# Performance work log

Measured on AMD Instinct MI355X. Metric: run time of the kernel, lower is better.

The kernel has to match this reference:

```python
"""Hybrid parallel-head-group backbone for a flow-matching generator over latent tokens.

Two trunk layers; each layer = adaLN-modulated RMSNorm -> ONE combined input projection whose
columns are split among three parallel head groups (multi-head latent attention with a
decoupled 2-D axial rotary key, FNet-style 2-D Fourier mixing, short gated depthwise conv),
per-group RMSNorm, concatenation, ONE output projection, gated residual; then an adaLN-modulated
gated ConvFFN (depthwise width-3 conv on the gate branch). Context tokens form an un-noised
prefix processed by the same weights, modulated by c_ctx, reading only context tokens.

Inputs : x (BATCH, SEQ, D_MODEL), c (BATCH, D_MODEL), ctx (BATCH, CTX_LEN, D_MODEL), c_ctx (D_MODEL,)
         plus per-layer parameters stacked on a leading DEPTH axis.
Output : latent stream (BATCH, SEQ, D_MODEL).
"""
import jax, jax.numpy as jnp
from jax import lax

D_MODEL = 1024
BATCH = 8
SEQ = 2048
DEPTH = 2

CTX_LEN = 256
GRID_W = 64
MLA_HEADS = 4
QK_NOPE = 128
QK_ROPE = 64
V_DIM = 128
Q_LORA = 384
KV_LORA = 256
MLA_W = MLA_HEADS * V_DIM
FNET_GROUPS = 4
FNET_W = 256
CONV_W = 256
D_MIX = MLA_W + FNET_W + CONV_W
MLA_IN = Q_LORA + KV_LORA + QK_ROPE
D_IN = MLA_IN + FNET_W + 3 * CONV_W
D_FF = 2816
ROPE_THETA = 10000.0
Q_BLOCK = 128
EPS = 1e-6
SM_SCALE = (QK_NOPE + QK_ROPE) ** -0.5


def rmsnorm(x, g):
    xf = x.astype(jnp.float32)
    y = xf * lax.rsqrt(jnp.mean(xf * xf, axis=-1, keepdims=True) + EPS)
    return (y * g.astype(jnp.float32)).astype(x.dtype)


def modulate(h, shift, scale):
    return h * (1 + scale) + shift


def dwconv3(x, w, b):
    xp = jnp.pad(x, ((0, 0), (1, 1), (0, 0)))
    return xp[:, :-2] * w[0] + xp[:, 1:-1] * w[1] + xp[:, 2:] * w[2] + b


def axial_rope_tables(n_tokens):
    rows = n_tokens // GRID_W
    r = jnp.repeat(jnp.arange(rows), GRID_W).astype(jnp.float32)
    cidx = jnp.tile(jnp.arange(GRID_W), rows).astype(jnp.float32)
    half = QK_ROPE // 2
    inv = ROPE_THETA ** (-jnp.arange(0, half, 2, dtype=jnp.float32) / half)
    ang = jnp.stack([r[:, None] * inv, cidx[:, None] * inv], axis=1)
    return jnp.cos(ang), jnp.sin(ang)


def apply_axial_rope(x, cos, sin):
    shp = x.shape
    xf = x.astype(jnp.float32).reshape(shp[:-1] + (2, 2, QK_ROPE // 4))
    x1, x2 = xf[..., 0, :], xf[..., 1, :]
    out = jnp.stack([x1 * cos - x2 * sin, x1 * sin + x2 * cos], axis=-2)
    return out.reshape(shp).astype(x.dtype)


def mla_project(p, w_uq, q_norm_g, w_ukv, kv_norm_g, rope):
    cq = rmsnorm(p[..., :Q_LORA], q_norm_g)
    ckv = rmsnorm(p[..., Q_LORA:Q_LORA + KV_LORA], kv_norm_g)
    k_rope = p[..., Q_LORA + KV_LORA:]
    q = jnp.einsum('blr,rhd->blhd', cq, w_uq)
    kv = jnp.einsum('blr,rhd->blhd', ckv, w_ukv)
    q_nope, q_rope = q[..., :QK_NOPE], q[..., QK_NOPE:]
    k_nope, v = kv[..., :QK_NOPE], kv[..., QK_NOPE:]
    if rope is not None:
        cos, sin = rope
        q_rope = apply_axial_rope(q_rope, cos[:, None], sin[:, None])
        k_rope = apply_axial_rope(k_rope, cos, sin)
    return q_nope, q_rope, k_nope, k_rope, v


def mla_attend(q_n, q_r, k_n, k_r, v):
    s = (jnp.einsum('bqhd,bkhd->bhqk', q_n, k_n)
         + jnp.einsum('bqhr,bkr->bhqk', q_r, k_r)).astype(jnp.float32) * SM_SCALE
    p = jax.nn.softmax(s, axis=-1).astype(v.dtype)
    return jnp.einsum('bhqk,bkhd->bqhd', p, v)


def mla_attend_blocked(q_n, q_r, k_n, k_r, v):
    B, L, H, _ = q_n.shape
    nb = L // Q_BLOCK
    qn_b = jnp.moveaxis(q_n.reshape(B, nb, Q_BLOCK, H, QK_NOPE), 1, 0)
    qr_b = jnp.moveaxis(q_r.reshape(B, nb, Q_BLOCK, H, QK_ROPE), 1, 0)
    out = lax.map(lambda qs: mla_attend(qs[0], qs[1], k_n, k_r, v), (qn_b, qr_b))
    return jnp.moveaxis(out, 0, 1).reshape(B, L, H * V_DIM)


def fourier_mix(u):
    B, L, _ = u.shape
    ug = u.astype(jnp.float32).reshape(B, L, FNET_GROUPS, FNET_W // FNET_GROUPS)
    y = jnp.fft.fft2(ug, axes=(1, 3), norm='ortho').real
    return y.reshape(B, L, FNET_W).astype(u.dtype)


def short_gated_conv(p, w, b):
    bg, cg, xv = p[..., :CONV_W], p[..., CONV_W:2 * CONV_W], p[..., 2 * CONV_W:]
    return bg * dwconv3(cg * xv, w, b)


def merge_groups(att, p_rest, sconv_w, sconv_b, out_norm_g, w_out):
    y_f = fourier_mix(p_rest[..., :FNET_W])
    y_c = short_gated_conv(p_rest[..., FNET_W:], sconv_w, sconv_b)
    y = jnp.concatenate([rmsnorm(att, out_norm_g[:MLA_W]),
                         rmsnorm(y_f, out_norm_g[MLA_W:MLA_W + FNET_W]),
                         rmsnorm(y_c, out_norm_g[MLA_W + FNET_W:])], axis=-1)
    return y @ w_out


def conv_ffn(x, shift, scale, g, w_up, cw, cb, w_down):
    h = modulate(rmsnorm(x, g), shift, scale)
    u = h @ w_up
    gate = dwconv3(u[..., :D_FF], cw, cb)
    return (jax.nn.silu(gate) * u[..., D_FF:]) @ w_down


def setup_inputs(seed: int = 0) -> dict:
    key = jax.random.key(seed)
    ks = jax.random.split(key, 24)
    f32 = jnp.float32
    nrm = lambda k, shp, s: jax.random.normal(k, shp, f32) * s
    L = DEPTH
    return {
        "x": nrm(ks[0], (BATCH, SEQ, D_MODEL), 1.0),
        "c": nrm(ks[1], (BATCH, D_MODEL), 1.0),
        "ctx": nrm(ks[2], (BATCH, CTX_LEN, D_MODEL), 1.0),
        "c_ctx": nrm(ks[3], (D_MODEL,), 1.0),
        "ada_w": nrm(ks[4], (L, D_MODEL, 6 * D_MODEL), D_MODEL ** -0.5),
        "ada_b": nrm(ks[5], (L, 6 * D_MODEL), 0.02),
        "norm1_g": 1.0 + nrm(ks[6], (L, D_MODEL), 0.02),
        "w_in": nrm(ks[7], (L, D_MODEL, D_IN), D_MODEL ** -0.5),
        "q_norm_g": 1.0 + nrm(ks[8], (L, Q_LORA), 0.02),
        "kv_norm_g": 1.0 + nrm(ks[9], (L, KV_LORA), 0.02),
        "w_uq": nrm(ks[10], (L, Q_LORA, MLA_HEADS, QK_NOPE + QK_ROPE), Q_LORA ** -0.5),
        "w_ukv": nrm(ks[11], (L, KV_LORA, MLA_HEADS, QK_NOPE + V_DIM), KV_LORA ** -0.5),
        "sconv_w": nrm(ks[12], (L, 3, CONV_W), 3 ** -0.5),
        "sconv_b": nrm(ks[13], (L, CONV_W), 0.02),
        "out_norm_g": 1.0 + nrm(ks[14], (L, D_MIX), 0.02),
        "w_out": nrm(ks[15], (L, D_MIX, D_MODEL), D_MIX ** -0.5),
        "norm2_g": 1.0 + nrm(ks[16], (L, D_MODEL), 0.02),
        "w_up": nrm(ks[17], (L, D_MODEL, 2 * D_FF), D_MODEL ** -0.5),
        "ffconv_w": nrm(ks[18], (L, 3, D_FF), 3 ** -0.5),
        "ffconv_b": nrm(ks[19], (L, D_FF), 0.02),
        "w_down": nrm(ks[20], (L, D_FF, D_MODEL), D_FF ** -0.5),
        "final_g": 1.0 + nrm(ks[21], (D_MODEL,), 0.02),
    }


def reference(x, c, ctx, c_ctx, ada_w, ada_b, norm1_g, w_in, q_norm_g, kv_norm_g, w_uq, w_ukv,
              sconv_w, sconv_b, out_norm_g, w_out, norm2_g, w_up, ffconv_w, ffconv_b, w_down,
              final_g):
    B, S, _ = x.shape
    rope = axial_rope_tables(S)
    x_lat, x_ctx = x, ctx
    for l in range(DEPTH):
        last = l == DEPTH - 1
        mod_l = (jax.nn.silu(c) @ ada_w[l] + ada_b[l])[:, None, :]
        mod_c = (jax.nn.silu(c_ctx) @ ada_w[l] + ada_b[l])[None, None, :]
        sh1, sc1, ga1, sh2, sc2, ga2 = jnp.split(mod_l, 6, axis=-1)
        csh1, csc1, cga1, csh2, csc2, cga2 = jnp.split(mod_c, 6, axis=-1)

        p_lat = modulate(rmsnorm(x_lat, norm1_g[l]), sh1, sc1) @ w_in[l]
        p_ctx = modulate(rmsnorm(x_ctx, norm1_g[l]), csh1, csc1) @ w_in[l]
        ql_n, ql_r, kl_n, kl_r, vl = mla_project(p_lat[..., :MLA_IN], w_uq[l], q_norm_g[l],
                                                 w_ukv[l], kv_norm_g[l], rope)
        qc_n, qc_r, kc_n, kc_r, vc = mla_project(p_ctx[..., :MLA_IN], w_uq[l], q_norm_g[l],
                                                 w_ukv[l], kv_norm_g[l], None)
        k_n = jnp.concatenate([kc_n, kl_n], axis=1)
        k_r = jnp.concatenate([kc_r, kl_r], axis=1)
        v = jnp.concatenate([vc, vl], axis=1)
        att_lat = mla_attend_blocked(ql_n, ql_r, k_n, k_r, v)
        y_lat = merge_groups(att_lat, p_lat[..., MLA_IN:], sconv_w[l], sconv_b[l],
                             out_norm_g[l], w_out[l])
        x_lat_new = x_lat + ga1 * y_lat
        if not last:
            att_ctx = mla_attend(qc_n, qc_r, kc_n, kc_r, vc).reshape(B, -1, MLA_W)
            y_ctx = merge_groups(att_ctx, p_ctx[..., MLA_IN:], sconv_w[l], sconv_b[l],
                                 out_norm_g[l], w_out[l])
            x_ctx = x_ctx + cga1 * y_ctx
        x_lat = x_lat_new

        x_lat = x_lat + ga2 * conv_ffn(x_lat, sh2, sc2, norm2_g[l], w_up[l], ffconv_w[l],
                                       ffconv_b[l], w_down[l])
        if not last:
            x_ctx = x_ctx + cga2 * conv_ffn(x_ctx, csh2, csc2, norm2_g[l], w_up[l], ffconv_w[l],
                                            ffconv_b[l], w_down[l])
    return rmsnorm(x_lat, final_g)
```

## Files before the change

kernel.hip:

```cpp
#include <hip/hip_runtime.h>
#include <hip/hip_bf16.h>
#include <cstdio>
#include <cstdint>
#include <cmath>
namespace pg8 {
#define PG8_LAS __attribute__((address_space(3)))
typedef unsigned short bf16_t;
typedef short bf16x8 __attribute__((ext_vector_type(8)));
typedef float f32x4 __attribute__((ext_vector_type(4)));
typedef float f32x2 __attribute__((ext_vector_type(2)));
typedef unsigned u32x4 __attribute__((ext_vector_type(4)));
typedef unsigned u32x2 __attribute__((ext_vector_type(2)));
constexpr int BM = 256, BK = 64, HALF = 128, HTB = HALF * BK * 2  , STAGE_BYTES = 8 * HTB, NXCD = 8, WGM = 8;

__host__ __device__ __forceinline__ int lds_byte(int r, int c) { const int st = (r >> 4) * 2 + (c >> 5), rr = r & 15, cc = c & 31, ob = rr * 64 + cc * 2; return st * 1024 + (ob ^ (((ob >> 9) & 1) << 5)); }
__host__ __device__ __forceinline__ void stage_rc(int b, int& R, int& C) { const int st = b / 1024, sb = b % 1024, swz = sb ^ (((sb >> 9) & 1) << 5); R = (st >> 1) * 16 + swz / 64; C = (st & 1) * 32 + (swz % 64) / 2; }
__host__ __device__ __forceinline__ int perm32(int rho) { const int n = rho >> 4, i = rho & 15; return 8 * (i >> 2) + 4 * n + (i & 3); }

struct Unit { int pm, pn, arow, kofs, nt; };
struct Gemm { const bf16_t* A; const bf16_t* Bt; int nM, nN, K, lda; };

struct StaticOrder {
    int nM, nN, nwg, G, c, ntk;
    __device__ __forceinline__ void init(int nM_, int nN_, int G_, int c_, int K_) { nM = nM_; nN = nN_; nwg = nM * nN; G = G_; c = c_; ntk = K_ / BK; }
    __device__ __forceinline__ bool next_mn(int i, int& pm, int& pn) const {
        const long L = (long)i * G + c; if (L >= nwg) return false;
        int wgid = (int)L; { const int q = nwg / NXCD, r = nwg % NXCD, xcd = wgid % NXCD, off = wgid / NXCD; wgid = (xcd < r ? xcd * (q + 1) : r * (q + 1) + (xcd - r) * q) + off; }
        const int nig = WGM * nN, gid = wgid / nig, fm = gid * WGM, gsz = (nM - fm) < WGM ? (nM - fm) : WGM;
        pm = fm + ((wgid % nig) % gsz); pn = (wgid % nig) / gsz; return true;
    }
    typedef Unit UnitT;
    __device__ __forceinline__ bool next(int i, Unit& u) const { if (!next_mn(i, u.pm, u.pn)) return false; u.arow = u.pm * BM; u.kofs = 0; u.nt = ntk; return true; }
};

__device__ __forceinline__ unsigned cvt_pk_bf16(float lo, float hi) { unsigned r; asm volatile("v_cvt_pk_bf16_f32 %0, %1, %2" : "=v"(r) : "v"(lo), "v"(hi)); return r; }

template <class Epi, class Sched>
__device__ __forceinline__ void gemm_phase(PG8_LAS unsigned char* lds, const Gemm g, const Sched& S, const Epi& E) {
    int tid = threadIdx.x; asm volatile("" : "+v"(tid));
    const int wid = __builtin_amdgcn_readfirstlane(tid >> 6), lane = tid & 63, wr = wid >> 2, wc = wid & 3, fr = lane & 15, fq = lane >> 4;
    const int K = g.K, lda = g.lda;
    unsigned voffA[2], voffB[2];
#pragma unroll
    for (int i = 0; i < 2; ++i) { int R, C; stage_rc(tid * 16 + i * 8192, R, C); const int Rb = Epi::PERM ? ((R & ~31) + perm32(R & 31)) : R;
        voffA[i] = (unsigned)(R * lda + C) * 2u; voffB[i] = (unsigned)(Rb * K + C) * 2u; }
    const size_t kstep = (size_t)(BK * 2);
    const size_t hstepA = (size_t)HALF * lda * 2, hstepB = (size_t)HALF * K * 2;
    const size_t tstepB = 2 * hstepB;
    const unsigned ldsw = (unsigned)wid * 1024u;
    const int aoff = lds_byte(wr * 64 + fr, fq * 8), boff = lds_byte(wc * 32 + fr, fq * 8);
#define PG8_SA(b, h) (((b) * 2 + (h)) * HTB)
#define PG8_SB(b, h) ((4 + (b) * 2 + (h)) * HTB)
#define PG8_STAGE(bufoff, gbase, voff) do { _Pragma("unroll") for (int _i = 0; _i < 2; ++_i) \
        __builtin_amdgcn_global_load_lds((const unsigned*)((const char*)(gbase) + (voff)[_i]), (PG8_LAS unsigned*)(lds + (bufoff) + ldsw + _i * 8192), 16, 0, 0); } while (0)
#define PG8_LDA(dst, b, h) do { _Pragma("unroll") for (int m = 0; m < 4; ++m) _Pragma("unroll") for (int k = 0; k < 2; ++k) dst[m][k] = *(const PG8_LAS bf16x8*)(lds + PG8_SA(b, h) + aoff + m * 2048 + k * 1024); } while (0)
#define PG8_LDB(dst, b, h) do { _Pragma("unroll") for (int n = 0; n < 2; ++n) _Pragma("unroll") for (int k = 0; k < 2; ++k) dst[n][k] = *(const PG8_LAS bf16x8*)(lds + PG8_SB(b, h) + boff + n * 2048 + k * 1024); } while (0)
#define PG8_MMA(ai, bj, At, Bt) do { __builtin_amdgcn_s_setprio(1); _Pragma("unroll") for (int m = 0; m < 4; ++m) _Pragma("unroll") for (int n = 0; n < 2; ++n) _Pragma("unroll") for (int k = 0; k < 2; ++k) \
        acc[ai][bj][m][n] = __builtin_amdgcn_mfma_f32_16x16x32_bf16(Bt[n][k], At[m][k], acc[ai][bj][m][n], 0, 0, 0); __builtin_amdgcn_s_setprio(0); } while (0)
#define PG8_WAIT_V(n) asm volatile("s_waitcnt vmcnt(" #n ")" ::: "memory")
#define PG8_WAIT_L(n) asm volatile("s_waitcnt lgkmcnt(" #n ")" ::: "memory")
#define PG8_BAR __builtin_amdgcn_s_barrier()
#define PG8_SCHED __builtin_amdgcn_sched_barrier(0)
    typename Sched::UnitT cur, nxt; int ui = 0;
    if (!S.next(0, cur)) return;
    f32x4 acc[2][2][4][2];
#pragma unroll
    for (int a = 0; a < 2; ++a)
#pragma unroll
        for (int b = 0; b < 2; ++b)
#pragma unroll
            for (int m = 0; m < 4; ++m)
#pragma unroll
                for (int n = 0; n < 2; ++n) acc[a][b][m][n] = (f32x4){0.f, 0.f, 0.f, 0.f};
    bf16x8 At[4][2], B0[2][2], B1[2][2];
    const char* cA = (const char*)g.A + (ptrdiff_t)cur.arow * (ptrdiff_t)(lda * 2) + cur.kofs * 2; const char* cB = (const char*)g.Bt + (size_t)cur.pn * tstepB + cur.kofs * 2;
    if constexpr (Epi::PREFETCH) E.prefetch(cur, wid, lane);
    PG8_STAGE(PG8_SB(0, 0), cB, voffB); PG8_STAGE(PG8_SB(0, 1), cB + hstepB, voffB); PG8_STAGE(PG8_SA(0, 0), cA, voffA); PG8_STAGE(PG8_SA(0, 1), cA + hstepA, voffA);
    if (wr == 1) PG8_BAR;
    PG8_WAIT_V(2); PG8_BAR;
    PG8_STAGE(PG8_SB(1, 0), cB + kstep, voffB); PG8_STAGE(PG8_SA(1, 0), cA + kstep, voffA); PG8_STAGE(PG8_SB(1, 1), cB + hstepB + kstep, voffB);
    PG8_WAIT_V(6); PG8_BAR;
    for (;;) {
        const bool has_next = S.next(ui + 1, nxt);
        const char* nA = has_next ? (const char*)g.A + (ptrdiff_t)nxt.arow * (ptrdiff_t)(lda * 2) + nxt.kofs * 2 : cA; const char* nB = has_next ? (const char*)g.Bt + (size_t)nxt.pn * tstepB + nxt.kofs * 2 : cB;
        const int nt = cur.nt;
        for (int t = 0; t < nt; t += 2) {
            const bool last = (t == nt - 2);
            const char* a1 = cA + (size_t)(t + 1) * kstep;
            const char* a2 = last ? nA : cA + (size_t)(t + 2) * kstep; const char* b2 = last ? nB : cB + (size_t)(t + 2) * kstep;
            const char* a3 = a2 + kstep; const char* b3 = b2 + kstep;
            PG8_LDB(B0, 0, 0); PG8_LDB(B1, 0, 1); PG8_SCHED; PG8_LDA(At, 0, 0); PG8_STAGE(PG8_SA(1, 1), a1 + hstepA, voffA);
            PG8_WAIT_V(8); PG8_WAIT_L(0); PG8_BAR; PG8_MMA(0, 0, At, B0); PG8_MMA(0, 1, At, B1); PG8_BAR; PG8_SCHED;
            PG8_LDA(At, 0, 1); PG8_STAGE(PG8_SB(0, 0), b2, voffB); PG8_STAGE(PG8_SB(0, 1), b2 + hstepB, voffB); PG8_STAGE(PG8_SA(0, 0), a2, voffA);
            PG8_WAIT_V(8); PG8_WAIT_L(0); PG8_BAR; PG8_MMA(1, 0, At, B0); PG8_MMA(1, 1, At, B1); PG8_BAR; PG8_SCHED;
            PG8_LDB(B0, 1, 0); PG8_LDB(B1, 1, 1); PG8_SCHED; PG8_LDA(At, 1, 0); PG8_STAGE(PG8_SA(0, 1), a2 + hstepA, voffA);
            PG8_WAIT_V(8); PG8_WAIT_L(0); PG8_BAR; PG8_MMA(0, 0, At, B0); PG8_MMA(0, 1, At, B1); PG8_BAR; PG8_SCHED;
            PG8_LDA(At, 1, 1); PG8_STAGE(PG8_SB(1, 0), b3, voffB); PG8_STAGE(PG8_SB(1, 1), b3 + hstepB, voffB); PG8_STAGE(PG8_SA(1, 0), a3, voffA);
            PG8_WAIT_V(8); PG8_WAIT_L(0); PG8_BAR; PG8_MMA(1, 0, At, B0); PG8_MMA(1, 1, At, B1); PG8_BAR; PG8_SCHED;
        }
        if (wr == 0) PG8_BAR;
        E(acc, cur, wr, wc, fr, fq);
        if (!has_next) break;
        if constexpr (Epi::PREFETCH) E.prefetch(nxt, wid, lane);
#pragma unroll
        for (int a = 0; a < 2; ++a)
#pragma unroll
            for (int b = 0; b < 2; ++b)
#pragma unroll
                for (int m = 0; m < 4; ++m)
#pragma unroll
                    for (int n = 0; n < 2; ++n) acc[a][b][m][n] = (f32x4){0.f, 0.f, 0.f, 0.f};
        cur = nxt; cA = nA; cB = nB; ++ui;
        if (wr == 1) PG8_BAR;
    }
    PG8_WAIT_V(0);
    PG8_BAR;
#undef PG8_SA
#undef PG8_SB
#undef PG8_STAGE
#undef PG8_LDA
#undef PG8_LDB
#undef PG8_MMA
#undef PG8_WAIT_V
#undef PG8_WAIT_L
#undef PG8_BAR
#undef PG8_SCHED
}
}
namespace pg8 {
constexpr float RMS_EPS = 1e-6f;
template <class T> __device__ __forceinline__ T gld(const void* base, unsigned boff) { return *(const T*)((const char*)base + boff); }
template <class T> __device__ __forceinline__ void gst(void* base, unsigned boff, T v) { *(T*)((char*)base + boff) = v; }
constexpr int EX_XF = 0, EX_XL = 512, EX_CW = 1024, EX_RS = 1536, EX_BL = 1792, EX_SSX = 2304, EX_FLOATS = 6400;
constexpr int MLAT_ = 16384;
__device__ __forceinline__ void dma_ssx(const float* ssx, int arow, PG8_LAS float* xb, int wid, int lane) {
#pragma unroll
    for (int i = 0; i < 2; ++i) { const int ch = 2 * wid + i;
        __builtin_amdgcn_global_load_lds((const unsigned*)((const char*)ssx + (ptrdiff_t)arow * 64 + ch * 1024 + lane * 16), (PG8_LAS unsigned*)(xb + EX_SSX + ch * 256), 16, 0, 0); }
}
__device__ __forceinline__ void rs_from_ssx(PG8_LAS float* xb, int t) {
    if (t < 256) { const PG8_LAS f32x4* p = (const PG8_LAS f32x4*)(xb + EX_SSX + t * 16); const f32x4 a = p[0], b = p[1], c = p[2], d = p[3];
        const float ss = (((a[0] + a[1]) + (a[2] + a[3])) + ((b[0] + b[1]) + (b[2] + b[3]))) + (((c[0] + c[1]) + (c[2] + c[3])) + ((d[0] + d[1]) + (d[2] + d[3])));
        xb[EX_RS + t] = __builtin_amdgcn_rsqf(ss * (1.0f / 1024.0f) + RMS_EPS); }
}

struct EpiWin {
    static constexpr bool PERM = true, PREFETCH = true;
    bf16_t* O; int ldc; float* ssq;
    const float* ssx; const float* pb;
    PG8_LAS float* xb;
    __device__ __forceinline__ void prefetch(const Unit& u, int wid, int lane) const {
        if (ssx == nullptr) return;
        dma_ssx(ssx, u.arow, xb, wid, lane);
        if (wid == 0) __builtin_amdgcn_global_load_lds((const unsigned*)(pb + (u.pm < 64 ? (u.pm >> 3) : 8) * 2048 + u.pn * BM + lane * 4), (PG8_LAS unsigned*)(xb + EX_BL), 16, 0, 0);
    }
    __device__ __forceinline__ void operator()(const f32x4 (&acc)[2][2][4][2], const Unit& u, int wr, int wc, int fr_in, int fq_in) const {
        int t_ = threadIdx.x; asm volatile("" : "+v"(t_)); const int fr = t_ & 15, fq = (t_ >> 4) & 3; (void)fr_in; (void)fq_in;
        const int row0 = u.pm * BM + wr * 64 + fr; const int col0 = u.pn * BM + wc * 32 + 8 * fq; const int tc0 = wc * 32 + 8 * fq;
        const bool fused = ssx != nullptr;
        if (fused) { rs_from_ssx(xb, t_); asm volatile("s_waitcnt lgkmcnt(0)" ::: "memory"); __builtin_amdgcn_s_barrier(); asm volatile("" ::: "memory"); }
        f32x4 bv[2][2];
#pragma unroll
        for (int bj = 0; bj < 2; ++bj)
#pragma unroll
            for (int n = 0; n < 2; ++n) bv[bj][n] = fused ? *(const PG8_LAS f32x4*)(xb + EX_BL + tc0 + bj * HALF + 4 * n) : (f32x4){0.f, 0.f, 0.f, 0.f};
#pragma unroll
        for (int ai = 0; ai < 2; ++ai)
#pragma unroll
            for (int m = 0; m < 4; ++m) { const int tr = ai * HALF + wr * 64 + m * 16 + fr; const int row = u.pm * BM + tr; const unsigned ob = ((unsigned)row * (unsigned)ldc + (unsigned)col0) * 2u;
                const float rs = fused ? xb[EX_RS + tr] : 1.0f;
#pragma unroll
                for (int bj = 0; bj < 2; ++bj) { const f32x4 v0 = acc[ai][bj][m][0] * rs + bv[bj][0], v1 = acc[ai][bj][m][1] * rs + bv[bj][1];
                    u32x4 w; w.x = cvt_pk_bf16(v0[0], v0[1]); w.y = cvt_pk_bf16(v0[2], v0[3]); w.z = cvt_pk_bf16(v1[0], v1[1]); w.w = cvt_pk_bf16(v1[2], v1[3]);
                    gst<u32x4>(O, ob + bj * HALF * 2, w);
                    const int hf = 2 * u.pn + bj;
                    if (hf < 5) {
                        float s = (v0[0] * v0[0] + v0[1] * v0[1]) + (v0[2] * v0[2] + v0[3] * v0[3]) + (v1[0] * v1[0] + v1[1] * v1[1]) + (v1[2] * v1[2] + v1[3] * v1[3]);
                        s += __shfl_xor(s, 16); s += __shfl_xor(s, 32);
                        if (fq == 0) gst<float>(ssq, ((unsigned)row * 20u + hf * 4 + wc) * 4u, s);
                    } }
                if (m & 1) asm volatile("" ::: "memory"); }
        if (fused) { asm volatile("s_waitcnt lgkmcnt(0)" ::: "memory"); __builtin_amdgcn_s_barrier(); asm volatile("" ::: "memory"); }
        (void)row0;
    }
};

struct EpiFold {
    static constexpr bool PERM = true, PREFETCH = false;
    bf16_t* WinT; unsigned lstride;
    __device__ __forceinline__ void operator()(const f32x4 (&acc)[2][2][4][2], const Unit& u, int wr, int wc, int fr_in, int fq_in) const {
        int t_ = threadIdx.x; asm volatile("" : "+v"(t_)); const int fr = t_ & 15, fq = (t_ >> 4) & 3; (void)fr_in; (void)fq_in;
        bf16_t* O = WinT + (size_t)(u.pn >> 2) * lstride;
        const int row0 = 768 + u.pm * BM + wr * 64 + fr; const int col0 = (u.pn & 3) * BM + wc * 32 + 8 * fq;
#pragma unroll
        for (int ai = 0; ai < 2; ++ai)
#pragma unroll
            for (int m = 0; m < 4; ++m) { const unsigned ob = ((unsigned)(row0 + ai * HALF + m * 16) * 1024u + (unsigned)col0) * 2u;
#pragma unroll
                for (int bj = 0; bj < 2; ++bj) { const f32x4 v0 = acc[ai][bj][m][0], v1 = acc[ai][bj][m][1];
                    u32x4 w; w.x = cvt_pk_bf16(v0[0], v0[1]); w.y = cvt_pk_bf16(v0[2], v0[3]); w.z = cvt_pk_bf16(v1[0], v1[1]); w.w = cvt_pk_bf16(v1[2], v1[3]);
                    gst<u32x4>(O, ob + bj * HALF * 2, w); } }
    }
};

struct EpiQ {
    static constexpr bool PERM = false, PREFETCH = false;
    bf16_t* Q; const float* ssq; const float* ropec; const float* ropes;
    __device__ __forceinline__ void operator()(const f32x4 (&acc)[2][2][4][2], const Unit& u, int wr, int wc, int fr_in, int fq_in) const {
        int t_ = threadIdx.x; asm volatile("" : "+v"(t_)); const int fr = t_ & 15, fq = (t_ >> 4) & 3; (void)fr_in; (void)fq_in;
        const int row0 = u.pm * BM + wr * 64 + fr; const bool lat = u.pm < 64;
#pragma unroll
        for (int ai = 0; ai < 2; ++ai)
#pragma unroll
            for (int m = 0; m < 4; ++m) { const int row = row0 + ai * HALF + m * 16;
                const unsigned sb = ((unsigned)row * 20u + 3u * fq) * 4u; float ss = (gld<float>(ssq, sb) + gld<float>(ssq, sb + 4)) + gld<float>(ssq, sb + 8);
                ss += __shfl_xor(ss, 16); ss += __shfl_xor(ss, 32);
                const float rs = __builtin_amdgcn_rsqf(ss * (1.0f / 384.0f) + RMS_EPS);
                const int t = row & 2047;
#pragma unroll
                for (int bj = 0; bj < 2; ++bj) { const int gcol = u.pn * BM + bj * HALF + wc * 32;
                    const int w = gcol % 192; f32x4 x1 = acc[ai][bj][m][0] * rs, x2 = acc[ai][bj][m][1] * rs;
                    if (lat && w >= 128) { const int pos = (w >= 160) ? (t & 63) : (t >> 6);
                        const unsigned rb = (unsigned)(pos * 16 + 4 * fq) * 4u; const f32x4 c = gld<f32x4>(ropec, rb), s = gld<f32x4>(ropes, rb);
                        const f32x4 y1 = x1 * c - x2 * s, y2 = x1 * s + x2 * c; x1 = y1; x2 = y2; }
                    const unsigned qb = ((unsigned)row * 768u + (unsigned)(gcol + 4 * fq)) * 2u;
                    u32x2 a; a.x = cvt_pk_bf16(x1[0], x1[1]); a.y = cvt_pk_bf16(x1[2], x1[3]); gst<u32x2>(Q, qb, a);
                    u32x2 b; b.x = cvt_pk_bf16(x2[0], x2[1]); b.y = cvt_pk_bf16(x2[2], x2[3]); gst<u32x2>(Q, qb + 32, b); }
                if (m & 1) asm volatile("" ::: "memory"); }
    }
};

struct EpiKV {
    static constexpr bool PERM = true, PREFETCH = false;
    bf16_t* Kb; bf16_t* Vb; const float* ssq;
    __device__ __forceinline__ void operator()(const f32x4 (&acc)[2][2][4][2], const Unit& u, int wr, int wc, int fr_in, int fq_in) const {
        int t_ = threadIdx.x; asm volatile("" : "+v"(t_)); const int fr = t_ & 15, fq = (t_ >> 4) & 3; (void)fr_in; (void)fq_in;
        const int row0 = u.pm * BM + wr * 64 + fr; const int cw = wc * 32 + 8 * fq;
#pragma unroll
        for (int ai = 0; ai < 2; ++ai)
#pragma unroll
            for (int m = 0; m < 4; ++m) { const int row = row0 + ai * HALF + m * 16;
                const unsigned sb = ((unsigned)row * 20u + 12u + 2u * fq) * 4u; float ss = gld<float>(ssq, sb) + gld<float>(ssq, sb + 4);
                ss += __shfl_xor(ss, 16); ss += __shfl_xor(ss, 32);
                const float rs = __builtin_amdgcn_rsqf(ss * (1.0f / 256.0f) + RMS_EPS);
#pragma unroll
                for (int bj = 0; bj < 2; ++bj) { const f32x4 v0 = acc[ai][bj][m][0] * rs, v1 = acc[ai][bj][m][1] * rs;
                    u32x4 w; w.x = cvt_pk_bf16(v0[0], v0[1]); w.y = cvt_pk_bf16(v0[2], v0[3]); w.z = cvt_pk_bf16(v1[0], v1[1]); w.w = cvt_pk_bf16(v1[2], v1[3]);
                    if (bj == 0) gst<u32x4>(Kb, ((unsigned)row * 768u + (unsigned)(192 * u.pn + cw)) * 2u, w);
                    else gst<u32x4>(Vb, ((unsigned)row * 512u + (unsigned)(128 * u.pn + cw)) * 2u, w); }
                if (m & 1) asm volatile("" ::: "memory"); }
    }
};

struct EpiFnet {
    static constexpr bool PERM = true, PREFETCH = false;
    bf16_t* Y; int rowbase, seqlen; float scale; unsigned slice_stride;
    __device__ __forceinline__ void operator()(const f32x4 (&acc)[2][2][4][2], const Unit& u, int wr, int wc, int fr_in, int fq_in) const {
        int t_ = threadIdx.x; asm volatile("" : "+v"(t_)); const int fr = t_ & 15, fq = (t_ >> 4) & 3; (void)fr_in; (void)fq_in;
        const int k0 = u.pm * BM + wr * 64 + fr; const int cw = wc * 32 + 8 * fq;
        bf16_t* Yb = Y + (size_t)(u.kofs >> 10) * slice_stride;
#pragma unroll
        for (int ai = 0; ai < 2; ++ai)
#pragma unroll
            for (int m = 0; m < 4; ++m) { const int row = rowbase + u.pn * seqlen + k0 + ai * HALF + m * 16; const unsigned yb = ((unsigned)row * 256u + (unsigned)cw) * 2u;
#pragma unroll
                for (int bj = 0; bj < 2; ++bj) { const f32x4 v0 = acc[ai][bj][m][0] * scale, v1 = acc[ai][bj][m][1] * scale;
                    u32x4 w; w.x = cvt_pk_bf16(v0[0], v0[1]); w.y = cvt_pk_bf16(v0[2], v0[3]); w.z = cvt_pk_bf16(v1[0], v1[1]); w.w = cvt_pk_bf16(v1[2], v1[3]);
                    gst<u32x4>(Yb, yb + bj * HALF * 2, w); } }
    }
};

template <bool F32BASE> struct EpiRes {
    static constexpr bool PERM = true, PREFETCH = false;
    const float* base_lat; const float* base_ctx;
    bf16_t* X; const float* mod; int gofs;
    const float* png; const float* pscmod; int pscofs;
    const float* ng; const float* scmod; int scofs; float* ssx;
    float gmul;
    bf16_t* part;
    __device__ __forceinline__ void operator()(const f32x4 (&acc)[2][2][4][2], const Unit& u, int wr, int wc, int fr_in, int fq_in) const {
        int t_ = threadIdx.x; asm volatile("" : "+v"(t_)); const int fr = t_ & 15, fq = (t_ >> 4) & 3; (void)fr_in; (void)fq_in;
        if (part != nullptr && u.pm >= 64) {
            const int sl = u.kofs < 2304 ? u.kofs / 384 : 6 + (u.kofs - 2304) / 256;
            const int prow0 = (u.pm - 64) * BM + wr * 64 + fr; const int pcol0 = u.pn * BM + wc * 32 + 8 * fq; bf16_t* pb_ = part + (size_t)sl * (2048u * 1024u);
#pragma unroll
            for (int ai = 0; ai < 2; ++ai)
#pragma unroll
                for (int m = 0; m < 4; ++m) { const unsigned off = ((unsigned)(prow0 + ai * HALF + m * 16) * 1024u + (unsigned)pcol0) * 2u;
#pragma unroll
                    for (int bj = 0; bj < 2; ++bj) { const f32x4 v0 = acc[ai][bj][m][0], v1 = acc[ai][bj][m][1];
                        u32x4 w; w.x = cvt_pk_bf16(v0[0], v0[1]); w.y = cvt_pk_bf16(v0[2], v0[3]); w.z = cvt_pk_bf16(v1[0], v1[1]); w.w = cvt_pk_bf16(v1[2], v1[3]);
                        gst<u32x4>(pb_, off + (unsigned)(bj * HALF) * 2u, w); } }
            return;
        }
        const bool lat = u.pm < 64; const int r = lat ? (u.pm >> 3) : 8;
        constexpr bool f32base = F32BASE; const float* bf = lat ? base_lat : base_ctx;
        const float* gate = mod + r * 6144 + gofs;
        const int frow0 = (lat ? u.pm : u.pm - 64) * BM + wr * 64 + fr; const int col0 = u.pn * BM + wc * 32 + 8 * fq;
        const int grow0 = u.pm * BM + wr * 64 + fr;
        const bool scaled = ng != nullptr;
        float ss[8];
#pragma unroll
        for (int q = 0; q < 8; ++q) ss[q] = 0.f;
#pragma unroll
        for (int bj = 0; bj < 2; ++bj) {
            f32x4 gv[2], gs[2], gp[2];
#pragma unroll
            for (int n = 0; n < 2; ++n) { const unsigned cb = (unsigned)(col0 + bj * HALF + n * 4) * 4u; gv[n] = gld<f32x4>(gate, cb) * gmul;
                gs[n] = scaled ? gld<f32x4>(ng, cb) * (gld<f32x4>(scmod, (unsigned)(r * 6144 + scofs) * 4u + cb) + 1.0f) : (f32x4){1.f, 1.f, 1.f, 1.f};
                if constexpr (!f32base) { const f32x4 d = gld<f32x4>(png, cb) * (gld<f32x4>(pscmod, (unsigned)(r * 6144 + pscofs) * 4u + cb) + 1.0f);
                    gp[n] = (f32x4){__builtin_amdgcn_rcpf(d[0]), __builtin_amdgcn_rcpf(d[1]), __builtin_amdgcn_rcpf(d[2]), __builtin_amdgcn_rcpf(d[3])}; }
                else gp[n] = (f32x4){1.f, 1.f, 1.f, 1.f}; }
#pragma unroll
            for (int ai = 0; ai < 2; ++ai) {
                f32x4 x0[4], x1[4];
#pragma unroll
                for (int m = 0; m < 4; ++m) { const unsigned o2 = ((unsigned)(grow0 + ai * HALF + m * 16) * 1024u + (unsigned)(col0 + bj * HALF)) * 2u;
                    const unsigned fo = ((unsigned)(frow0 + ai * HALF + m * 16) * 1024u + (unsigned)(col0 + bj * HALF)) * 4u;
                    if constexpr (f32base) { x0[m] = gld<f32x4>(bf, fo); x1[m] = gld<f32x4>(bf, fo + 16u); }
                    else { const u32x4 bw = gld<u32x4>(X, o2); x0[m] = __builtin_bit_cast(f32x4, (u32x4){bw.x << 16, bw.x & 0xffff0000u, bw.y << 16, bw.y & 0xffff0000u});
                        x1[m] = __builtin_bit_cast(f32x4, (u32x4){bw.z << 16, bw.z & 0xffff0000u, bw.w << 16, bw.w & 0xffff0000u}); } }
                asm volatile("" ::: "memory");
#pragma unroll
                for (int m = 0; m < 4; ++m) { const unsigned o2 = ((unsigned)(grow0 + ai * HALF + m * 16) * 1024u + (unsigned)(col0 + bj * HALF)) * 2u;
                    f32x4 y0 = x0[m], y1 = x1[m];
                    if constexpr (!f32base) { y0 = y0 * gp[0]; y1 = y1 * gp[1]; }
                    y0 = y0 + gv[0] * acc[ai][bj][m][0]; y1 = y1 + gv[1] * acc[ai][bj][m][1];
                    ss[ai * 4 + m] += ((y0[0] * y0[0] + y0[1] * y0[1]) + (y0[2] * y0[2] + y0[3] * y0[3])) + ((y1[0] * y1[0] + y1[1] * y1[1]) + (y1[2] * y1[2] + y1[3] * y1[3]));
                    asm volatile("" : "+v"(ss[ai * 4 + m]));
                    const f32x4 h0 = y0 * gs[0], h1 = y1 * gs[1];
                    u32x4 hw; hw.x = cvt_pk_bf16(h0[0], h0[1]); hw.y = cvt_pk_bf16(h0[2], h0[3]); hw.z = cvt_pk_bf16(h1[0], h1[1]); hw.w = cvt_pk_bf16(h1[2], h1[3]);
                    gst<u32x4>(X, o2, hw); }
                asm volatile("" ::: "memory"); }
        }
        if (scaled) {
#pragma unroll
            for (int q = 0; q < 8; ++q) { float s = ss[q]; s += __shfl_xor(s, 16); s += __shfl_xor(s, 32);
                if (fq == 0) gst<float>(ssx, ((unsigned)(grow0 + (q >> 2) * HALF + (q & 3) * 16) * 16u + (unsigned)(4 * u.pn + wc)) * 4u, s); } }
    }
};

#ifndef DPP_UP
#define DPP_UP 0x121
#define DPP_DN 0x12F
#endif
struct UnitUp : Unit { int nrows; };
struct EpiUp {
    static constexpr bool PERM = true, PREFETCH = true;
    bf16_t* act; const float* cw; const float* cb; PG8_LAS float* xb;
    const float* ssx; const float* ub;
    __device__ __forceinline__ void prefetch(const UnitUp& u, int wid, int lane) const {
        dma_ssx(ssx, u.arow, xb, wid, lane);
        { const int arr = wid >> 1, half = wid & 1; const float* src = (arr < 3 ? cw + arr * 2816 : cb) + u.pn * HALF + half * 64 + lane;
          __builtin_amdgcn_global_load_lds((const unsigned*)src, (PG8_LAS unsigned*)(xb + EX_CW + arr * 128 + half * 64), 4, 0, 0); }
        if (wid < 2) { const int a0 = u.arow < 0 ? 0 : u.arow; const int b0 = a0 >= MLAT_ ? 8 : (a0 >> 11); const int bb_ = b0 + wid > 8 ? 8 : b0 + wid;
            __builtin_amdgcn_global_load_lds((const unsigned*)(ub + bb_ * 5632 + u.pn * BM + lane * 4), (PG8_LAS unsigned*)(xb + EX_BL + wid * 256), 16, 0, 0); }
    }
    __device__ __forceinline__ void operator()(f32x4 (&acc)[2][2][4][2], const UnitUp& u, int wr, int wc, int fr_in, int fq_in) const {
        int t_ = threadIdx.x; asm volatile("" : "+v"(t_)); const int fr = t_ & 15, fq = (t_ >> 4) & 3; (void)fr_in; (void)fq_in;
        const int lane = fq * 16 + fr;
        const int ccol = wc * 32 + 8 * fq;
        const int gc = u.pn * HALF + ccol;
        PG8_LAS float* CW = xb + EX_CW;
        rs_from_ssx(xb, t_);
        asm volatile("s_waitcnt lgkmcnt(0)" ::: "memory"); __builtin_amdgcn_s_barrier(); asm volatile("" ::: "memory");
        unsigned rowflags;
        { unsigned pmask = 0u;
          const int a0 = u.arow < 0 ? 0 : u.arow, e0 = u.arow + 255;
          const int seam = (a0 >= MLAT_) ? (1 << 30) : (((a0 >> 11) + 1) << 11);
          const bool straddle = e0 >= seam;
          const PG8_LAS float* bl = xb + EX_BL + ccol;
          const f32x4 ug0 = *(const PG8_LAS f32x4*)(bl), ug1 = *(const PG8_LAS f32x4*)(bl + 4), uv0 = *(const PG8_LAS f32x4*)(bl + HALF), uv1 = *(const PG8_LAS f32x4*)(bl + HALF + 4);
#pragma unroll
          for (int ai = 0; ai < 2; ++ai)
#pragma unroll
            for (int m = 0; m < 4; ++m) { const int tr = ai * HALF + wr * 64 + m * 16 + fr; const int g = u.arow + tr;
                const int pos = g < MLAT_ ? (g & 2047) : ((g - MLAT_) & 255); const int last = g < MLAT_ ? 2047 : 255;
                if (pos == 0) pmask |= 1u << (4 * ai + m); if (pos == last) pmask |= 256u << (4 * ai + m);
                const float rs = xb[EX_RS + tr];
                acc[ai][0][m][0] = acc[ai][0][m][0] * rs + ug0; acc[ai][0][m][1] = acc[ai][0][m][1] * rs + ug1;
                acc[ai][1][m][0] = acc[ai][1][m][0] * rs + uv0; acc[ai][1][m][1] = acc[ai][1][m][1] * rs + uv1; }
          if (straddle) {
              const f32x4 dg0 = *(const PG8_LAS f32x4*)(bl + 256) - ug0, dg1 = *(const PG8_LAS f32x4*)(bl + 260) - ug1, dv0 = *(const PG8_LAS f32x4*)(bl + 256 + HALF) - uv0, dv1 = *(const PG8_LAS f32x4*)(bl + 260 + HALF) - uv1;
#pragma unroll
              for (int ai = 0; ai < 2; ++ai)
#pragma unroll
                for (int m = 0; m < 4; ++m) { const int g = u.arow + ai * HALF + wr * 64 + m * 16 + fr; const float sel = (g >= seam) ? 1.0f : 0.0f;
                    acc[ai][0][m][0] += dg0 * sel; acc[ai][0][m][1] += dg1 * sel; acc[ai][1][m][0] += dv0 * sel; acc[ai][1][m][1] += dv1 * sel; } }
          rowflags = pmask; }
        PG8_LAS float* XF = xb + EX_XF; PG8_LAS float* XL = xb + EX_XL;
        const bool isF = (fr == 0), isL = (fr == 15);
#pragma unroll
        for (int ai = 0; ai < 2; ++ai) { const int blk = 2 * ai + wr;
            f32x4 s0, s1;
#pragma unroll
            for (int e = 0; e < 4; ++e) { s0[e] = isF ? acc[ai][0][0][0][e] : acc[ai][0][3][0][e]; s1[e] = isF ? acc[ai][0][0][1][e] : acc[ai][0][3][1][e]; }
            PG8_LAS float* dst = xb + (isF ? EX_XF : EX_XL) + blk * 128 + ccol;
            if (isF || isL) { *(PG8_LAS f32x4*)dst = s0; *(PG8_LAS f32x4*)(dst + 4) = s1; } }
        asm volatile("s_waitcnt lgkmcnt(0)" ::: "memory"); __builtin_amdgcn_s_barrier(); asm volatile("" ::: "memory");
        const int lup = (lane & 48) | ((lane - 1) & 15), ldn = (lane & 48) | ((lane + 1) & 15);
#pragma unroll
        for (int ai = 0; ai < 2; ++ai) { const int blk = 2 * ai + wr;
#pragma unroll
            for (int n = 0; n < 2; ++n) {
                const f32x4 w0 = *(const PG8_LAS f32x4*)(CW + ccol + 4 * n), w1 = *(const PG8_LAS f32x4*)(CW + 128 + ccol + 4 * n), w2 = *(const PG8_LAS f32x4*)(CW + 256 + ccol + 4 * n), bb = *(const PG8_LAS f32x4*)(CW + 384 + ccol + 4 * n);
                f32x4 xprev = (f32x4){0.f, 0.f, 0.f, 0.f}, xnext = (f32x4){0.f, 0.f, 0.f, 0.f};
                if (blk > 0) xprev = *(const PG8_LAS f32x4*)(XL + (blk - 1) * 128 + ccol + 4 * n);
                if (blk < 3) xnext = *(const PG8_LAS f32x4*)(XF + (blk + 1) * 128 + ccol + 4 * n);
#pragma unroll
                for (int e = 0; e < 4; ++e) {
                    float cur[4], up[4], dn[4];
#pragma unroll
                    for (int m = 0; m < 4; ++m) cur[m] = acc[ai][0][m][n][e];
#pragma unroll
                    for (int m = 0; m < 4; ++m) {
                        const float tu = isL ? (m > 0 ? cur[m > 0 ? m - 1 : 0] : xprev[e]) : cur[m];
                        const float td = isF ? (m < 3 ? cur[m < 3 ? m + 1 : 3] : xnext[e]) : cur[m];
                        up[m] = __shfl(tu, lup); dn[m] = __shfl(td, ldn); }
                    float rr[4];
#pragma unroll
                    for (int m = 0; m < 4; ++m) { const float upv = ((rowflags >> (4 * ai + m)) & 1u) ? 0.f : up[m], dnv = ((rowflags >> (8 + 4 * ai + m)) & 1u) ? 0.f : dn[m];
                        const float cv = w0[e] * upv + w1[e] * cur[m] + w2[e] * dnv + bb[e];
                        const float sg = cv * __builtin_amdgcn_rcpf(1.0f + __expf(-cv));
                        rr[m] = sg * acc[ai][1][m][n][e]; }
                    asm volatile("" : "+v"(rr[0]), "+v"(rr[1]), "+v"(rr[2]), "+v"(rr[3]));
#pragma unroll
                    for (int m = 0; m < 4; ++m) acc[ai][0][m][n][e] = rr[m];
                }
            }
#pragma unroll
            for (int m = 0; m < 4; ++m) { const int tr = ai * HALF + wr * 64 + m * 16 + fr; const int g = u.arow + tr;
                if (tr >= 1 && tr <= 254 && g < u.nrows) { const f32x4 v0 = acc[ai][0][m][0], v1 = acc[ai][0][m][1];
                    u32x4 w; w.x = cvt_pk_bf16(v0[0], v0[1]); w.y = cvt_pk_bf16(v0[2], v0[3]); w.z = cvt_pk_bf16(v1[0], v1[1]); w.w = cvt_pk_bf16(v1[2], v1[3]);
                    gst<u32x4>(act, ((unsigned)g * 2816u + (unsigned)gc) * 2u, w); } }
            asm volatile("" ::: "memory");
        }
        asm volatile("s_waitcnt lgkmcnt(0)" ::: "memory"); __builtin_amdgcn_s_barrier(); asm volatile("" ::: "memory");
    }
};
}
namespace att {
using bf16x8 = __attribute__((ext_vector_type(8))) short;
using s16x4  = __attribute__((ext_vector_type(4))) short;
using f32x16 = __attribute__((ext_vector_type(16))) float;
using u32x4  = __attribute__((ext_vector_type(4))) unsigned;
typedef unsigned short bf16_t;
constexpr int NW = 8, QBLK = 32, KVBLK = 64;
constexpr int LDQ = 768, LDK = 768, LDV = 512, LDO = 1024;
constexpr float SCALE = 0.07216878364870322f;
constexpr float THR = 8.f;
constexpr int SHM_V = KVBLK * 128 * 2, SHM_K = KVBLK * 192 * 2;
constexpr int OFF_V = 0, OFF_K = 2 * SHM_V, OFF_WS = 2 * SHM_V + 2 * SHM_K, OFF_QR = OFF_WS + NW * 64 * 4, SHM_ATTN = OFF_QR + NW * 4096;
#define KSWZ(row, colB) ((row) * 384 + ((colB) ^ (((row) & 7) << 4)))
#define SBAR() __builtin_amdgcn_sched_barrier(0)
__device__ __forceinline__ int crow(int r, int hi) { return (r & 3) + 8 * (r >> 2) + 4 * hi; }
__device__ __forceinline__ unsigned cvtpk(float lo, float hi) { unsigned r; asm volatile("v_cvt_pk_bf16_f32 %0, %1, %2" : "=v"(r) : "v"(lo), "v"(hi)); return r; }

__device__ __forceinline__ void partialSM(f32x16& p0, f32x16& p1, float& m_reg, float& mn, float& alpha) {
  constexpr float C = SCALE * 1.4426950408889634f;
  float pmax = p0[0];
#pragma unroll
  for (int r = 1; r < 16; ++r) pmax = fmaxf(pmax, p0[r]);
#pragma unroll
  for (int r = 0; r < 16; ++r) pmax = fmaxf(pmax, p1[r]);
  { auto rr = __builtin_amdgcn_permlane32_swap(__float_as_uint(pmax), __float_as_uint(pmax), false, false);
    pmax = fmaxf(__uint_as_float(rr[0]), __uint_as_float(rr[1])); }
  if (__builtin_expect(__all(pmax - m_reg <= THR / SCALE), 1)) { mn = m_reg; alpha = 1.f; }
  else { mn = fmaxf(m_reg, pmax); alpha = __builtin_amdgcn_exp2f((m_reg - mn) * C); m_reg = mn; }
  float mnC = -mn * C;
#pragma unroll
  for (int r = 0; r < 16; ++r) p0[r] = fmaf(p0[r], C, mnC);
#pragma unroll
  for (int r = 0; r < 16; ++r) p1[r] = fmaf(p1[r], C, mnC);
#pragma unroll
  for (int r = 0; r < 16; ++r) p0[r] = __builtin_amdgcn_exp2f(p0[r]);
}
__device__ __forceinline__ void finishSM(f32x16& p0, f32x16& p1, float alpha, float& l_reg, bf16x8& pa0, bf16x8& pa1, bf16x8& pa2, bf16x8& pa3) {
#pragma unroll
  for (int r = 0; r < 16; ++r) p1[r] = __builtin_amdgcn_exp2f(p1[r]);
  float ps = 0;
#pragma unroll
  for (int r = 0; r < 16; ++r) ps += p0[r];
#pragma unroll
  for (int r = 0; r < 16; ++r) ps += p1[r];
  { auto rr = __builtin_amdgcn_permlane32_swap(__float_as_uint(ps), __float_as_uint(ps), false, false);
    ps = __uint_as_float(rr[0]) + __uint_as_float(rr[1]); }
  l_reg = l_reg * alpha + ps;
#define PK4(P, BASE, OUT) do { unsigned a0 = cvtpk(P[BASE + 0], P[BASE + 1]), a1 = cvtpk(P[BASE + 2], P[BASE + 3]);   \
    unsigned b0 = cvtpk(P[BASE + 4], P[BASE + 5]), b1 = cvtpk(P[BASE + 6], P[BASE + 7]);                              \
    auto r0 = __builtin_amdgcn_permlane32_swap(a0, b0, false, false); auto r1 = __builtin_amdgcn_permlane32_swap(a1, b1, false, false); \
    u32x4 w = {r0[0], r1[0], r0[1], r1[1]}; OUT = *reinterpret_cast<bf16x8*>(&w); } while (0)
  PK4(p0, 0, pa0); PK4(p0, 8, pa1); PK4(p1, 0, pa2); PK4(p1, 8, pa3);
#undef PK4
}
__device__ __forceinline__ void qkt(f32x16& p0, f32x16& p1, const char* Ks, const bf16x8* qr, const char* Qr, int r32, int hi) {
  p0 = f32x16{}; p1 = f32x16{};
#pragma unroll
  for (int d0 = 0; d0 < 12; ++d0) { int cb = (d0 * 16 + hi * 8) * 2;
    bf16x8 b0 = *reinterpret_cast<const bf16x8*>(Ks + KSWZ(r32, cb));
    bf16x8 b1 = *reinterpret_cast<const bf16x8*>(Ks + KSWZ(32 + r32, cb));
    bf16x8 q;
    if (d0 < 8) q = qr[d0];
    else q = *reinterpret_cast<const bf16x8*>(Qr + r32 * 128 + ((((d0 - 8) * 16 + hi * 8) * 2) ^ ((r32 & 7) << 4)));
    p0 = __builtin_amdgcn_mfma_f32_32x32x16_bf16(b0, q, p0, 0, 0, 0);
    p1 = __builtin_amdgcn_mfma_f32_32x32x16_bf16(b1, q, p1, 0, 0, 0); }
}
__device__ __forceinline__ int v_st(int k, int c) { const int kk = (k & ~0xC) | ((k & 4) << 1) | ((k & 8) >> 1); return ((kk >> 3) * 4 + (c >> 5)) * 512 + ((kk & 7) * 32 + (c & 31)) * 2; }
__device__ __forceinline__ int v_rd_base(int lane) { return ((lane & 3) << 3) | (((lane >> 2) & 3) << 6) | (((lane >> 4) & 1) << 5) | (((lane >> 5) & 1) << 8); }
constexpr int v_rd_off(int d0, int ks, int half) { return d0 * 512 + ks * 4096 + half * 2048; }
template <int OFF> __device__ __forceinline__ s16x4 tr_read(int vb) {
  s16x4 r; asm volatile("ds_read_b64_tr_b16 %0, %1 offset:%2" : "=&v"(r) : "v"(vb), "i"(OFF) : "memory"); return r;
}
template <int D0> __device__ __forceinline__ void pv_one(f32x16& od, int vb, bf16x8 pa0, bf16x8 pa1, bf16x8 pa2, bf16x8 pa3) {
  const s16x4 l0 = tr_read<v_rd_off(D0, 0, 0)>(vb), h0 = tr_read<v_rd_off(D0, 0, 1)>(vb), l1 = tr_read<v_rd_off(D0, 1, 0)>(vb), h1 = tr_read<v_rd_off(D0, 1, 1)>(vb);
  const s16x4 l2 = tr_read<v_rd_off(D0, 2, 0)>(vb), h2 = tr_read<v_rd_off(D0, 2, 1)>(vb), l3 = tr_read<v_rd_off(D0, 3, 0)>(vb), h3 = tr_read<v_rd_off(D0, 3, 1)>(vb);
  asm volatile("s_waitcnt lgkmcnt(0)" ::: "memory"); SBAR();
#define PK(L, H) (bf16x8){L[0], L[1], L[2], L[3], H[0], H[1], H[2], H[3]}
  od = __builtin_amdgcn_mfma_f32_32x32x16_bf16(pa0, PK(l0, h0), od, 0, 0, 0);
  od = __builtin_amdgcn_mfma_f32_32x32x16_bf16(pa1, PK(l1, h1), od, 0, 0, 0);
  od = __builtin_amdgcn_mfma_f32_32x32x16_bf16(pa2, PK(l2, h2), od, 0, 0, 0);
  od = __builtin_amdgcn_mfma_f32_32x32x16_bf16(pa3, PK(l3, h3), od, 0, 0, 0);
#undef PK
}
__device__ __forceinline__ void pv_d0(f32x16* o, int vb, bf16x8 pa0, bf16x8 pa1, bf16x8 pa2, bf16x8 pa3) {
  pv_one<0>(o[0], vb, pa0, pa1, pa2, pa3); pv_one<1>(o[1], vb, pa0, pa1, pa2, pa3); pv_one<2>(o[2], vb, pa0, pa1, pa2, pa3); pv_one<3>(o[3], vb, pa0, pa1, pa2, pa3);
}

__device__ __forceinline__ void attn_unit(const bf16_t* __restrict__ Qb, const bf16_t* __restrict__ Kg, const bf16_t* __restrict__ Vg, bf16_t* __restrict__ Ob,
                                          int r0, int n0, int r1, int NT, char* lds) {
  int tid = threadIdx.x; asm volatile("" : "+v"(tid));
  const int wid = tid >> 6, lane = tid & 63, r32 = lane & 31, hi = lane >> 5;
  char* V_lds = lds + OFF_V; char* K_lds = lds + OFF_K;
  float* ws = (float*)(lds + OFF_WS) + wid * 64; float* li_l = ws; float* al_l = ws + 32;
  float m_reg = -1e30f, l_reg = 0; f32x16 o[4] = {}; bf16x8 qr[8];
  const bf16_t* Qw = Qb + (long)(wid * QBLK + r32) * LDQ + hi * 8;
  char* Qr = lds + OFF_QR + wid * 4096;
#pragma unroll
  for (int d0 = 0; d0 < 8; ++d0) qr[d0] = *reinterpret_cast<const bf16x8*>(Qw + d0 * 16);
#pragma unroll
  for (int d0 = 8; d0 < 12; ++d0) { const bf16x8 q = *reinterpret_cast<const bf16x8*>(Qw + d0 * 16);
    *reinterpret_cast<bf16x8*>(Qr + r32 * 128 + ((((d0 - 8) * 16 + hi * 8) * 2) ^ ((r32 & 7) << 4))) = q; }
  const int sr = tid >> 4, sc = (tid & 15) * 8, vst0 = v_st(sr, sc), vst1 = v_st(32 + sr, sc);
  unsigned kgo[3], kst[3];
#pragma unroll
  for (int i = 0; i < 3; ++i) { const int id = tid + 512 * i, kr_ = id / 24, kc_ = id % 24; kgo[i] = (unsigned)(kr_ * LDK + kc_ * 8) * 2u; kst[i] = (unsigned)KSWZ(kr_, kc_ * 16); }
  const unsigned vgo0 = (unsigned)(sr * LDV + sc) * 2u, vgo1 = vgo0 + 32u * LDV * 2u;
  const int vb0 = (int)(uintptr_t)V_lds + v_rd_base(lane);
  bf16x8 vs0, vs1, ks0, ks1, ks2;
#define TROW(j) ((j) < n0 ? r0 + 64 * (j) : r1 + 64 * ((j) - n0))
#define SLOAD(j) do { const long tr_ = TROW(j); const char* Vt = (const char*)(Vg + tr_ * LDV); const char* Kt = (const char*)(Kg + tr_ * LDK);     \
    vs0 = *reinterpret_cast<const bf16x8*>(Vt + vgo0); vs1 = *reinterpret_cast<const bf16x8*>(Vt + vgo1); \
    ks0 = *reinterpret_cast<const bf16x8*>(Kt + kgo[0]); ks1 = *reinterpret_cast<const bf16x8*>(Kt + kgo[1]); ks2 = *reinterpret_cast<const bf16x8*>(Kt + kgo[2]); } while (0)
#define SWRITE(b) do { *(bf16x8*)(V_lds + (b) * SHM_V + vst0) = vs0; *(bf16x8*)(V_lds + (b) * SHM_V + vst1) = vs1; \
    *(bf16x8*)(K_lds + (b) * SHM_K + kst[0]) = ks0; *(bf16x8*)(K_lds + (b) * SHM_K + kst[1]) = ks1; *(bf16x8*)(K_lds + (b) * SHM_K + kst[2]) = ks2; } while (0)
#define RESC(a) do { if (__any((a) < 1.f)) { if (hi == 0) al_l[r32] = (a); asm volatile("s_waitcnt lgkmcnt(0)" ::: "memory"); \
    _Pragma("unroll") for (int d = 0; d < 4; ++d) _Pragma("unroll") for (int r = 0; r < 16; ++r) o[d][r] *= al_l[crow(r, hi)]; } } while (0)
  f32x16 pA0, pA1, pB0, pB1; float mnA, mnB, alA, alB; bf16x8 pa0, pa1, pa2, pa3;
  SLOAD(0); asm volatile("s_waitcnt vmcnt(0)" ::: "memory"); SWRITE(0); __syncthreads();
  qkt(pA0, pA1, K_lds, qr, Qr, r32, hi); partialSM(pA0, pA1, m_reg, mnA, alA);
  SLOAD(1);
  asm volatile("s_waitcnt vmcnt(0)" ::: "memory"); SWRITE(1); __syncthreads();
  for (int j = 1; j + 1 < NT; j += 2) {
    SBAR(); qkt(pB0, pB1, K_lds + SHM_K, qr, Qr, r32, hi);
    finishSM(pA0, pA1, alA, l_reg, pa0, pa1, pa2, pa3); SBAR();
    SLOAD(j + 1); SBAR();
    pv_d0(o, vb0, pa0, pa1, pa2, pa3); partialSM(pB0, pB1, m_reg, mnB, alB);
    __syncthreads(); asm volatile("s_waitcnt vmcnt(0)" ::: "memory"); SWRITE(0);
    RESC(alB); __syncthreads();
    SBAR(); qkt(pA0, pA1, K_lds, qr, Qr, r32, hi);
    finishSM(pB0, pB1, alB, l_reg, pa0, pa1, pa2, pa3); SBAR();
    SLOAD(j + 2); SBAR();
    pv_d0(o, vb0 + SHM_V, pa0, pa1, pa2, pa3); partialSM(pA0, pA1, m_reg, mnA, alA);
    __syncthreads(); asm volatile("s_waitcnt vmcnt(0)" ::: "memory"); SWRITE(1);
    RESC(alA); __syncthreads();
  }
  SBAR(); qkt(pB0, pB1, K_lds + SHM_K, qr, Qr, r32, hi);
  finishSM(pA0, pA1, alA, l_reg, pa0, pa1, pa2, pa3); SBAR();
  pv_d0(o, vb0, pa0, pa1, pa2, pa3); partialSM(pB0, pB1, m_reg, mnB, alB);
  __syncthreads(); RESC(alB);
  finishSM(pB0, pB1, alB, l_reg, pa0, pa1, pa2, pa3); SBAR();
  pv_d0(o, vb0 + SHM_V, pa0, pa1, pa2, pa3);
  if (hi == 0) li_l[r32] = l_reg; asm volatile("s_waitcnt lgkmcnt(0)" ::: "memory");
  float rli[16];
#pragma unroll
  for (int r = 0; r < 16; ++r) rli[r] = __builtin_amdgcn_rcpf(li_l[crow(r, hi)]);
  __syncthreads();
  { bf16_t* stg = (bf16_t*)(lds + wid * 8192);
#pragma unroll
    for (int r = 0; r < 16; ++r) { const int orow = crow(r, hi);
#pragma unroll
      for (int d0 = 0; d0 < 4; ++d0) { const unsigned pk = cvtpk(o[d0][r] * rli[r], 0.f); stg[orow * 128 + d0 * 32 + r32] = (bf16_t)(pk & 0xffffu); } }
    asm volatile("s_waitcnt lgkmcnt(0)" ::: "memory");
    bf16_t* Ow = Ob + (long)(wid * QBLK) * LDO;
#pragma unroll
    for (int i = 0; i < 8; ++i) { const int row = i * 4 + (lane >> 4), ch = lane & 15; const u32x4 v = *(const u32x4*)(stg + row * 128 + ch * 8); *(u32x4*)(Ow + (long)row * LDO + ch * 8) = v; } }
  __syncthreads();
#undef TROW
#undef SLOAD
#undef SWRITE
#undef RESC
}
#undef KSWZ
#undef SBAR
}
constexpr int NWAVES = 8;
#ifndef MK_SPLIT
#define MK_SPLIT 0
#endif

constexpr int DM = 1024, NB = 8, SL = 2048, CL = 256, MLAT = NB * SL, MCTX = NB * CL, MT = MLAT + MCTX;
constexpr int NIN = 2048;
constexpr int FF = 2816, NUP = 2 * FF;
constexpr int NPH = 20;
constexpr float EPS = 1e-6f;

constexpr size_t MiB = 1u << 20;
constexpr size_t WS_CTL = 0, CTL_ZERO_BYTES = 64 * 1024;
constexpr size_t WS_MOD = 1 * MiB;
constexpr size_t WS_ROPE = 1 * MiB + 512 * 1024;
constexpr size_t WS_SSQ = 2 * MiB;
constexpr size_t WS_WIN = 4 * MiB, WIN_STRIDE = (size_t)NIN * DM * 2;
constexpr size_t WS_WUQ = 12 * MiB, WUQ_STRIDE = (size_t)768 * 384 * 2;
constexpr size_t WS_WUKV = 13 * MiB + 256 * 1024, WUKV_STRIDE = (size_t)1024 * 256 * 2;
constexpr size_t WS_WOUT = 14 * MiB + 512 * 1024, WOUT_STRIDE = (size_t)DM * DM * 2;
constexpr size_t WS_WUP = 19 * MiB, WUP_STRIDE = (size_t)NUP * DM * 2;
constexpr size_t WS_WDOWN = 41 * MiB, WDOWN_STRIDE = (size_t)DM * FF * 2;
constexpr size_t WS_DFT = 52 * MiB;
constexpr size_t WS_DFTC = 68 * MiB;
constexpr size_t WS_CST = 68 * MiB + 256 * 1024;
constexpr size_t WS_WF = 248 * MiB;
constexpr size_t WS_XCTX = 69 * MiB;
constexpr size_t WS_XN = 77 * MiB;
constexpr size_t WS_Q = WS_XN, WS_YC = WS_XN + 27 * MiB;
constexpr size_t WS_P = 113 * MiB;
constexpr size_t WS_YCAT = WS_P, WS_ACT = WS_P;
constexpr size_t WS_YFP = WS_P + 36 * MiB;
constexpr size_t WS_K = 185 * MiB;
constexpr size_t WS_V = 212 * MiB;
constexpr size_t WS_CPART = 212 * MiB;
constexpr size_t WS_ZT = 230 * MiB;
constexpr size_t WS_ZTC = WS_ZT + 16 * MiB;
constexpr size_t WS_SSX = 250 * MiB;
constexpr size_t WS_PB = 252 * MiB;
constexpr size_t WS_UB = 253 * MiB;
constexpr size_t WS_END = 254 * MiB;
static_assert(WS_WUQ + 2 * WUQ_STRIDE <= WS_WUKV && WS_WUKV + 2 * WUKV_STRIDE <= WS_WOUT && WS_WOUT + 2 * WOUT_STRIDE <= WS_WUP && WS_WUP + 2 * WUP_STRIDE <= WS_WDOWN && WS_WDOWN + 2 * WDOWN_STRIDE <= WS_DFT, "weights map");
static_assert(WS_SSQ + (size_t)MT * 80 <= WS_WIN && WS_XN + (size_t)MT * DM * 2 <= WS_P && WS_P + (size_t)MT * NIN * 2 <= WS_K && WS_K + (size_t)MT * 768 * 2 <= WS_V && WS_V + (size_t)MT * 512 * 2 <= WS_ZT, "activation map");
static_assert(WS_ACT + (size_t)MT * FF * 2 <= WS_V && WS_YC + (size_t)MT * 256 * 2 <= WS_P, "overlay map");
constexpr int CW_BAR = 4096;

constexpr int RING_OFF = 0, RING_BYTES = 131072;
constexpr int LDSCTL_OFF = RING_BYTES, MISC_OFF = LDSCTL_OFF + 320, PTR_OFF = LDSCTL_OFF + 512, EPIX_OFF = LDSCTL_OFF + 1024;
constexpr int LDS_BYTES = 163840;
static_assert(EPIX_OFF + 6400 * 4 <= LDS_BYTES, "LDS map");

#define GAS __attribute__((address_space(1)))
#define LAS __attribute__((address_space(3)))
typedef unsigned short bf16;
typedef unsigned v4u __attribute__((ext_vector_type(4)));
typedef unsigned v2u __attribute__((ext_vector_type(2)));
typedef float f32x4 __attribute__((ext_vector_type(4)));
typedef GAS unsigned gu32;
#define RLX_AGENT __ATOMIC_RELAXED, __HIP_MEMORY_SCOPE_AGENT
#define LDS_WAIT() asm volatile("s_waitcnt lgkmcnt(0)" ::: "memory")
#define VM_WAIT() asm volatile("s_waitcnt vmcnt(0)" ::: "memory")
__device__ __forceinline__ unsigned f2bf(float f) { unsigned u = __builtin_bit_cast(unsigned, f); return (u + 0x7fffu + ((u >> 16) & 1u)) >> 16; }
__device__ __forceinline__ unsigned pk2(float lo, float hi) { return f2bf(lo) | (f2bf(hi) << 16); }
__device__ __forceinline__ float bf2f(unsigned h) { return __builtin_bit_cast(float, h << 16); }

#define XB_TMO      128
#define XB_XCNT(j)  (256  + 64 * (j))
#define XB_XSUB(j)  (1280 + 64 * (j))
#define XB_XGEN(j)  (2304 + 64 * (j))
#define XB_TOP      3328
#define XB_TOPGEN   3392
#define XCD_BAR_WORDS 3456
#define XB_SPIN_CAP (1u << 20)
__device__ __forceinline__ unsigned xb_ld(unsigned* p)              { return __hip_atomic_load(p, __ATOMIC_RELAXED, __HIP_MEMORY_SCOPE_AGENT); }
__device__ __forceinline__ unsigned xb_add(unsigned* p, unsigned v) { return __hip_atomic_fetch_add(p, v, __ATOMIC_RELAXED, __HIP_MEMORY_SCOPE_AGENT); }
__device__ __forceinline__ unsigned xb_xcc_id() { return (unsigned)__builtin_amdgcn_s_getreg((3 << 11) | 20) & 0xFu; }
#define XB_SPIN(cond, bar) do { unsigned _sp = 0; while (cond) { __builtin_amdgcn_s_sleep(1); \
    if ((++_sp & 255u) == 0u) { if (xb_ld(&(bar)[XB_TMO])) break; if (_sp > XB_SPIN_CAP) { atomicAdd(&(bar)[XB_TMO], 1u); break; } } } } while (0)
struct XcdBarrier { unsigned* bar; unsigned x; volatile LAS unsigned* st; };
__device__ __forceinline__ XcdBarrier xcd_barrier_post(unsigned* bar, volatile LAS unsigned* st) {
    XcdBarrier b; b.bar = bar; b.x = xb_xcc_id(); b.st = st;
    if (threadIdx.x == 0) (void)xb_add(&bar[XB_XCNT(b.x)], 1u);
    return b;
}
__device__ __forceinline__ void xcd_barrier_complete(unsigned* bar, unsigned x, unsigned& nloc, unsigned& nx) {
    const unsigned G = gridDim.x * gridDim.y * gridDim.z;
    unsigned sum, cnt, mine, sp = 0u;
    for (;;) {
        sum = 0u; cnt = 0u; mine = 0u;
#pragma unroll
        for (unsigned j = 0; j < 16; ++j) { const unsigned c = xb_ld(&bar[XB_XCNT(j)]); sum += c; cnt += (c > 0u) ? 1u : 0u; mine = (j == x) ? c : mine; }
        if (sum == G) break;
        __builtin_amdgcn_s_sleep(1);
        if ((++sp & 255u) == 0u) { if (xb_ld(&bar[XB_TMO])) break; if (sp > XB_SPIN_CAP) { atomicAdd(&bar[XB_TMO], 1u); break; } }
    }
    nloc = mine > 0u ? mine : 1u; nx = cnt > 0u ? cnt : 1u;
}
__device__ __forceinline__ void xcd_barrier(const XcdBarrier& b) {
    asm volatile("s_waitcnt vmcnt(0)" ::: "memory");
    __syncthreads();
    if (threadIdx.x == 0) {
        unsigned* bar = b.bar;
        __builtin_amdgcn_s_waitcnt(0);
        unsigned nloc = b.st[0], nx = b.st[1];
        if (nloc == 0u) { xcd_barrier_complete(bar, b.x, nloc, nx); b.st[0] = nloc; b.st[1] = nx; }
        const unsigned old = xb_add(&bar[XB_XSUB(b.x)], 1u);
        const unsigned gen = old / nloc;
        if (old + 1u == (gen + 1u) * nloc) {
            __builtin_amdgcn_fence(__ATOMIC_RELEASE, "agent");
            asm volatile("s_waitcnt vmcnt(0)" ::: "memory");
            const unsigned og = xb_add(&bar[XB_TOP], 1u);
            const unsigned tg = og / nx;
            if (og + 1u == (tg + 1u) * nx) xb_add(&bar[XB_TOPGEN], 1u);
            else XB_SPIN(xb_ld(&bar[XB_TOPGEN]) == tg, bar);
            __builtin_amdgcn_fence(__ATOMIC_ACQUIRE, "agent");
            xb_add(&bar[XB_XGEN(b.x)], 1u);
            asm volatile("s_waitcnt vmcnt(0)" ::: "memory");
        } else {
            XB_SPIN(xb_ld(&bar[XB_XGEN(b.x)]) == gen, bar);
            __builtin_amdgcn_fence(__ATOMIC_ACQUIRE, "agent");
            asm volatile("s_waitcnt vmcnt(0)" ::: "memory");
        }
    }
    __syncthreads();
}

struct Args { const float* in[22]; float* out; unsigned char* ws; int ph_lo, ph_hi; };
enum { I_X = 0, I_C, I_CTX, I_CCTX, I_ADAW, I_ADAB, I_N1G, I_WIN, I_QNG, I_KVNG, I_WUQ, I_WUKV, I_SCW, I_SCB, I_ONG, I_WOUT, I_N2G, I_WUP, I_FCW, I_FCB, I_WDOWN, I_FING };

struct Frame {
    LAS unsigned char* lds; char* ldsg;
    volatile LAS unsigned* MISC;
    int tid, lane, wave, vcu, G, bx;
    unsigned char* ws; float* out;
};

__device__ __forceinline__ const float* inptr(const Frame& F, int i) {
    const LAS unsigned* T = (const LAS unsigned*)(F.lds + PTR_OFF) + 2 * i;
    const unsigned lo = __builtin_amdgcn_readfirstlane(T[0]), hi = __builtin_amdgcn_readfirstlane(T[1]);
    return (const float*)(const GAS float*)(((unsigned long long)hi << 32) | (unsigned long long)lo);
}
__device__ __forceinline__ float wave_sum(float v) {
#pragma unroll
    for (int o = 1; o < 64; o <<= 1) v += __shfl_xor(v, o);
    return v;
}

__device__ __forceinline__ void tr_item(const float* W, int ldw, int k0, int c0, bf16* WT, int ldt, int r0, const float* ks, LAS float* scr, int lane) {
    f32x4 v[8];
#pragma unroll
    for (int i = 0; i < 8; ++i) { const int kk = 8 * i + (lane >> 3); v[i] = *(const GAS f32x4*)(W + (size_t)(k0 + kk) * ldw + c0 + 4 * (lane & 7)); }
#pragma unroll
    for (int i = 0; i < 8; ++i) { const int kk = 8 * i + (lane >> 3); const float sc = ks ? ks[k0 + kk] : 1.0f; LAS float* d = scr + kk * 33 + 4 * (lane & 7);
        d[0] = v[i][0] * sc; d[1] = v[i][1] * sc; d[2] = v[i][2] * sc; d[3] = v[i][3] * sc; }
    LDS_WAIT(); asm volatile("" ::: "memory");
    const int c = lane & 7;
#pragma unroll
    for (int j = 0; j < 4; ++j) { const int n = (lane >> 3) + 8 * j; const LAS float* s = scr + (8 * c) * 33 + n;
        v4u o; o.x = pk2(s[0 * 33], s[1 * 33]); o.y = pk2(s[2 * 33], s[3 * 33]); o.z = pk2(s[4 * 33], s[5 * 33]); o.w = pk2(s[6 * 33], s[7 * 33]);
        *(GAS v4u*)(WT + (size_t)(r0 + n) * ldt + k0 + 8 * c) = o; }
    LDS_WAIT(); asm volatile("" ::: "memory");
}
__device__ __forceinline__ void p0_prologue(Frame& F, int sub) {
    unsigned char* ws = F.ws;
    float* MOD = (float*)(ws + WS_MOD);
    if (F.bx < 192 && (sub & 1)) {
        const int l = F.bx / 96, cb = F.bx % 96;
        LAS float* S = (LAS float*)(F.lds + F.wave * 4608);
        const float* cin = inptr(F, I_C); const float* cctx = inptr(F, I_CCTX);
        for (int i = F.lane; i < 9 * 128; i += 64) { const int r = i >> 7, kk = i & 127, k = 128 * F.wave + kk; const float cv = (r < 8) ? cin[r * 1024 + k] : cctx[k]; S[i] = cv / (1.0f + __expf(-cv)); }
        LDS_WAIT(); asm volatile("" ::: "memory");
        f32x4 acc[9];
#pragma unroll
        for (int r = 0; r < 9; ++r) acc[r] = (f32x4){0.f, 0.f, 0.f, 0.f};
        const int kr = F.lane >> 4, cl = F.lane & 15;
        const float* W = inptr(F, I_ADAW) + (size_t)l * 1024 * 6144 + (size_t)(128 * F.wave) * 6144 + 64 * cb + 4 * cl;
#pragma unroll 4
        for (int i = 0; i < 32; ++i) { const int kk = 4 * i + kr; const f32x4 w = *(const f32x4*)(W + (size_t)kk * 6144);
#pragma unroll
            for (int r = 0; r < 9; ++r) acc[r] += w * S[r * 128 + kk]; }
        LAS float* RED = (LAS float*)(F.lds + 40960);
#pragma unroll
        for (int r = 0; r < 9; ++r)
#pragma unroll
            for (int e = 0; e < 4; ++e) { float v = acc[r][e]; v += __shfl_xor(v, 16); v += __shfl_xor(v, 32); if (kr == 0) RED[(F.wave * 9 + r) * 64 + 4 * cl + e] = v; }
        __syncthreads();
        for (int i = F.tid; i < 576; i += 512) { const int r = i >> 6, col = i & 63; float s = 0.f;
#pragma unroll
            for (int w = 0; w < 8; ++w) s += RED[(w * 9 + r) * 64 + col];
            MOD[(size_t)(l * 9 + r) * 6144 + 64 * cb + col] = s + inptr(F, I_ADAB)[l * 6144 + 64 * cb + col]; }
        __syncthreads();
    }
    if (F.bx == 255 % F.G) {
        float* RC = (float*)(ws + WS_ROPE); float* RS = RC + 1024;
        for (int idx = F.tid; idx < 1024; idx += 512) { const int pos = idx >> 4, i = idx & 15; const float inv = powf(10000.0f, -(float)(2 * i) / 32.0f); const float ang = (float)pos * inv; RC[idx] = cosf(ang); RS[idx] = sinf(ang); }
    }
    LAS float* scr = (LAS float*)(F.lds + F.wave * 16384);
    const int gw = F.vcu * NWAVES + F.wave, NGW = F.G * NWAVES;
    constexpr int I_WINA = 22 * 16, I_WINB = 24 * 16, I_PAD = 8, I_FOLD = 64, I_UQ = 6 * 24, I_UKV = 4 * 32, I_OUT = 16 * 32, I_UP = 16 * 176, I_DOWN = 44 * 32;
    constexpr int PER_LAYER = I_WINA + I_WINB + I_PAD + I_FOLD + I_UQ + I_UKV + I_OUT + I_UP + I_DOWN;
    constexpr int I_DFT = 2048, I_DFTC = 256, I_CST = 512;
    constexpr int NITEMS = 2 * PER_LAYER + I_DFT + I_DFTC + I_CST;
    for (int it = gw; it < NITEMS; it += NGW) {
        int r = it;
        { int cat = 2; if (r < 2 * PER_LAYER) { const int q = r % PER_LAYER;
              cat = q < I_WINA + I_WINB + I_PAD ? 1 : q < I_WINA + I_WINB + I_PAD + I_FOLD ? 3 : q < I_WINA + I_WINB + I_PAD + I_FOLD + I_UQ + I_UKV + I_OUT ? 4 : q < PER_LAYER - I_DOWN ? 5 : 6; }
          if (!((sub >> cat) & 1)) continue; }
        if (r < 2 * PER_LAYER) {
            const int l = r / PER_LAYER; r -= l * PER_LAYER;
            bf16* WinT = (bf16*)(ws + WS_WIN + l * WIN_STRIDE);
            const float* win = inptr(F, I_WIN) + (size_t)l * 1024 * 1728;
            if (r < I_WINA) { const int kb = r / 22, nb = r % 22; tr_item(win, 1728, 64 * kb, 32 * nb, WinT, 1024, 32 * nb, nullptr, scr, F.lane); continue; } r -= I_WINA;
            if (r < I_WINB) { const int kb = r / 24, nb = r % 24; tr_item(win, 1728, 64 * kb, 960 + 32 * nb, WinT, 1024, 1280 + 32 * nb, nullptr, scr, F.lane); continue; } r -= I_WINB;
            if (r < I_PAD) { const v4u z = {0u, 0u, 0u, 0u};
#pragma unroll
                for (int j = 0; j < 16; ++j) { const int q = j * 64 + F.lane; *(GAS v4u*)(WinT + (size_t)(704 + 8 * r + (q >> 7)) * 1024 + (q & 127) * 8) = z; } continue; } r -= I_PAD;
            if (r < I_FOLD) { bf16* WF = (bf16*)(ws + WS_WF) + (size_t)l * 1024 * 256;
#pragma unroll 4
                for (int i = 0; i < 16; ++i) { const int k = 16 * r + i; const f32x4 v = *(const GAS f32x4*)(win + (size_t)k * 1728 + 704 + 4 * F.lane);
                    v2u o; o.x = pk2(v[0], v[1]); o.y = pk2(v[2], v[3]); *(GAS v2u*)(WF + (size_t)k * 256 + 4 * F.lane) = o; } continue; } r -= I_FOLD;
            if (r < I_UQ) { const int kb = r / 24, nb = r % 24; tr_item(inptr(F, I_WUQ) + (size_t)l * 384 * 768, 768, 64 * kb, 32 * nb, (bf16*)(ws + WS_WUQ + l * WUQ_STRIDE), 384, 32 * nb, inptr(F, I_QNG) + l * 384, scr, F.lane); continue; } r -= I_UQ;
            if (r < I_UKV) { const int kb = r / 32, nb = r % 32; tr_item(inptr(F, I_WUKV) + (size_t)l * 256 * 1024, 1024, 64 * kb, 32 * nb, (bf16*)(ws + WS_WUKV + l * WUKV_STRIDE), 256, 32 * nb, inptr(F, I_KVNG) + l * 256, scr, F.lane); continue; } r -= I_UKV;
            if (r < I_OUT) { const int kb = r / 32, nb = r % 32; tr_item(inptr(F, I_WOUT) + (size_t)l * 1024 * 1024, 1024, 64 * kb, 32 * nb, (bf16*)(ws + WS_WOUT + l * WOUT_STRIDE), 1024, 32 * nb, inptr(F, I_ONG) + l * 1024, scr, F.lane); continue; } r -= I_OUT;
            if (r < I_UP) { const int kb = r / 176, nb = r % 176;
                const int j = nb >> 3, h = (nb >> 2) & 1, q = nb & 3;
                tr_item(inptr(F, I_WUP) + (size_t)l * 1024 * NUP, NUP, 64 * kb, h * FF + 128 * j + 32 * q, (bf16*)(ws + WS_WUP + l * WUP_STRIDE), 1024, 32 * nb, nullptr, scr, F.lane); continue; } r -= I_UP;
            { const int kb = r / 32, nb = r % 32; tr_item(inptr(F, I_WDOWN) + (size_t)l * FF * 1024, 1024, 64 * kb, 32 * nb, (bf16*)(ws + WS_WDOWN + l * WDOWN_STRIDE), FF, 32 * nb, nullptr, scr, F.lane); continue; }
        }
        r -= 2 * PER_LAYER;
        if (r < I_DFT) { const int k1 = r; bf16* D = (bf16*)(ws + WS_DFT) + (size_t)k1 * 4096;
#pragma unroll
            for (int j = 0; j < 8; ++j) { const int n0 = 512 * j + 8 * F.lane; float v[8];
#pragma unroll
                for (int e = 0; e < 8; ++e) { const int n = n0 + e, n1 = n & 2047; const float x = (float)((k1 * n1) & 2047) * (1.0f / 1024.0f); v[e] = (n < 2048) ? cospif(x) : -sinpif(x); }
                v4u o; o.x = pk2(v[0], v[1]); o.y = pk2(v[2], v[3]); o.z = pk2(v[4], v[5]); o.w = pk2(v[6], v[7]); *(GAS v4u*)(D + n0) = o; }
            continue; }
        r -= I_DFT;
        if (r >= I_DFTC) { r -= I_DFTC;
            const int sn = r >> 8, g = (r >> 6) & 3, k2 = r & 63; float v[4];
#pragma unroll
            for (int e = 0; e < 4; ++e) { const int j = 4 * F.lane + e; const float x = (float)((k2 * (j & 63)) & 63) * (1.0f / 32.0f); v[e] = ((j >> 6) == g) ? (sn ? sinpif(x) : cospif(x)) : 0.0f; }
            v2u o; o.x = pk2(v[0], v[1]); o.y = pk2(v[2], v[3]); *(GAS v2u*)((bf16*)(ws + WS_CST) + (size_t)r * 256 + 4 * F.lane) = o; continue; }
        { const int k1 = r; bf16* D = (bf16*)(ws + WS_DFTC) + (size_t)k1 * 512; const int n0 = 8 * F.lane; float v[8];
#pragma unroll
            for (int e = 0; e < 8; ++e) { const int n = n0 + e, n1 = n & 255; const float x = (float)((k1 * n1) & 255) * (1.0f / 128.0f); v[e] = (n < 256) ? cospif(x) : -sinpif(x); }
            v4u o; o.x = pk2(v[0], v[1]); o.y = pk2(v[2], v[3]); o.z = pk2(v[4], v[5]); o.w = pk2(v[6], v[7]); *(GAS v4u*)(D + n0) = o; }
    }
}

__device__ __forceinline__ void bias_item(const bf16* WT, int n, const float* mod  , int shofs, float* out, int N, int lane) {
    const v4u w0 = *(const GAS v4u*)(WT + (size_t)n * 1024 + 16 * lane), w1 = *(const GAS v4u*)(WT + (size_t)n * 1024 + 16 * lane + 8);
    float wv[16];
    wv[0] = bf2f(w0.x & 0xffffu); wv[1] = bf2f(w0.x >> 16); wv[2] = bf2f(w0.y & 0xffffu); wv[3] = bf2f(w0.y >> 16); wv[4] = bf2f(w0.z & 0xffffu); wv[5] = bf2f(w0.z >> 16); wv[6] = bf2f(w0.w & 0xffffu); wv[7] = bf2f(w0.w >> 16);
    wv[8] = bf2f(w1.x & 0xffffu); wv[9] = bf2f(w1.x >> 16); wv[10] = bf2f(w1.y & 0xffffu); wv[11] = bf2f(w1.y >> 16); wv[12] = bf2f(w1.z & 0xffffu); wv[13] = bf2f(w1.z >> 16); wv[14] = bf2f(w1.w & 0xffffu); wv[15] = bf2f(w1.w >> 16);
    for (int b = 0; b < 9; ++b) { const float* sh = mod + b * 6144 + shofs + 16 * lane; float a = 0.f;
#pragma unroll
        for (int q = 0; q < 4; ++q) { const f32x4 s = *(const f32x4*)(sh + 4 * q); a += (s[0] * wv[4 * q] + s[1] * wv[4 * q + 1]) + (s[2] * wv[4 * q + 2] + s[3] * wv[4 * q + 3]); }
        a = wave_sum(a); if (lane == 0) out[(size_t)b * N + n] = a; }
}
__device__ __forceinline__ void bias_phase(Frame& F) {
    const int gw = F.vcu * NWAVES + F.wave, NGW = F.G * NWAVES; const float* MODp = (const float*)(F.ws + WS_MOD);
    for (int it = gw; it < 2048 + 2 * 5632; it += NGW) {
        if (it < 2048) bias_item((const bf16*)(F.ws + WS_WIN + WIN_STRIDE), it, MODp + 9 * 6144, 0, (float*)(F.ws + WS_PB) + 9 * 2048, 2048, F.lane);
        else { const int q = it - 2048, l = q / 5632, n = q % 5632; bias_item((const bf16*)(F.ws + WS_WUP + l * WUP_STRIDE), n, MODp + l * 9 * 6144, 3072, (float*)(F.ws + WS_UB) + (size_t)l * 9 * 5632, 5632, F.lane); }
    }
}

__device__ __forceinline__ void norm_mod_phase(Frame& F, const float* src_lat, const float* src_ctx, int nrows, const float* g, const float* mod  , int shofs, int scofs) {
    bf16* XN = (bf16*)(F.ws + WS_XN);
    const int gw = F.vcu * NWAVES + F.wave, NGW = F.G * NWAVES;
    constexpr int R = 3;
    for (int row0 = gw; row0 < nrows; row0 += R * NGW) {
        f32x4 v[R][4];
#pragma unroll
        for (int q = 0; q < R; ++q) { const int row = row0 + q * NGW; if (row < nrows) { const float* xr = row < MLAT ? src_lat + (size_t)row * DM : src_ctx + (size_t)(row - MLAT) * DM;
#pragma unroll
            for (int j = 0; j < 4; ++j) v[q][j] = *(const f32x4*)(xr + 256 * j + 4 * F.lane); } }
#pragma unroll
        for (int q = 0; q < R; ++q) { const int row = row0 + q * NGW; if (row < nrows) {
            const int r = row < MLAT ? (row >> 11) : 8;
            const float* sh = mod + r * 6144 + shofs; const float* sc = mod + r * 6144 + scofs; float ss = 0.f;
#pragma unroll
            for (int j = 0; j < 4; ++j) ss += (v[q][j][0] * v[q][j][0] + v[q][j][1] * v[q][j][1]) + (v[q][j][2] * v[q][j][2] + v[q][j][3] * v[q][j][3]);
            const float rstd = 1.0f / sqrtf(wave_sum(ss) * (1.0f / DM) + EPS);
#pragma unroll
            for (int j = 0; j < 4; ++j) { const int c = 256 * j + 4 * F.lane; const f32x4 gg = *(const f32x4*)(g + c), s1 = *(const f32x4*)(sc + c), s0 = *(const f32x4*)(sh + c);
                const f32x4 h = (v[q][j] * rstd) * gg * (s1 + 1.0f) + s0;
                v2u o; o.x = pk2(h[0], h[1]); o.y = pk2(h[2], h[3]); *(GAS v2u*)(XN + (size_t)row * DM + c) = o; } } }
    }
}
__device__ __forceinline__ void qkv_rows_phase(Frame& F, int l) {
    const bf16* P = (const bf16*)(F.ws + WS_P); bf16* Kb = (bf16*)(F.ws + WS_K); bf16* YC = (bf16*)F.out + (size_t)MT * 768;
    const float* RC = (const float*)(F.ws + WS_ROPE); const float* RS = RC + 1024;
    const float* scw = inptr(F, I_SCW) + l * 3 * 256; const float* scb = inptr(F, I_SCB) + l * 256;
    const int gw = F.vcu * NWAVES + F.wave, NGW = F.G * NWAVES;
    const int nrows_conv = (l == 0) ? MT : MLAT;
    for (int row = gw; row < MT; row += NGW) {
        const bool lat = row < MLAT; const int t = lat ? (row & 2047) : ((row - MLAT) & 255); const int L = lat ? SL : CL;
        const bf16* pr = P + (size_t)row * NIN;
        { const float v = bf2f(pr[640 + F.lane]); const float pv = __shfl_xor(v, 16); float o = v;
          if (lat) { const int j = F.lane, ax = j >> 5, i = j & 15, x2 = (j >> 4) & 1; const int pos = ax ? (t & 63) : (t >> 6); const float c = RC[pos * 16 + i], s = RS[pos * 16 + i];
              o = x2 ? (pv * s + v * c) : (v * c - pv * s); }
          const bf16 ob = (bf16)f2bf(o);
#pragma unroll
          for (int h = 0; h < 4; ++h) Kb[(size_t)row * 768 + 192 * h + 128 + F.lane] = ob; }
        if (row < nrows_conv) { const int c = 4 * F.lane;
            const v2u bgv = *(const GAS v2u*)(pr + 1280 + c);
            const v2u cg1 = *(const GAS v2u*)(pr + 1536 + c), xv1 = *(const GAS v2u*)(pr + 1792 + c);
            v2u cg0 = {0u, 0u}, xv0 = {0u, 0u}, cg2 = {0u, 0u}, xv2 = {0u, 0u};
            if (t > 0) { cg0 = *(const GAS v2u*)(pr - NIN + 1536 + c); xv0 = *(const GAS v2u*)(pr - NIN + 1792 + c); }
            if (t < L - 1) { cg2 = *(const GAS v2u*)(pr + NIN + 1536 + c); xv2 = *(const GAS v2u*)(pr + NIN + 1792 + c); }
            const f32x4 w0 = *(const f32x4*)(scw + c), w1 = *(const f32x4*)(scw + 256 + c), w2 = *(const f32x4*)(scw + 512 + c), bb = *(const f32x4*)(scb + c);
            float y[4];
#pragma unroll
            for (int e = 0; e < 4; ++e) { const unsigned sh = (e & 1) * 16; const unsigned m = 0xffffu;
                const unsigned b_ = ((e < 2 ? bgv.x : bgv.y) >> sh) & m;
                const unsigned c0_ = ((e < 2 ? cg0.x : cg0.y) >> sh) & m, x0_ = ((e < 2 ? xv0.x : xv0.y) >> sh) & m;
                const unsigned c1_ = ((e < 2 ? cg1.x : cg1.y) >> sh) & m, x1_ = ((e < 2 ? xv1.x : xv1.y) >> sh) & m;
                const unsigned c2_ = ((e < 2 ? cg2.x : cg2.y) >> sh) & m, x2_ = ((e < 2 ? xv2.x : xv2.y) >> sh) & m;
                const float u0 = bf2f(c0_) * bf2f(x0_), u1 = bf2f(c1_) * bf2f(x1_), u2 = bf2f(c2_) * bf2f(x2_);
                y[e] = bf2f(b_) * (w0[e] * u0 + w1[e] * u1 + w2[e] * u2 + bb[e]); }
            v2u o; o.x = pk2(y[0], y[1]); o.y = pk2(y[2], y[3]); *(GAS v2u*)(YC + (size_t)row * 256 + c) = o; }
    }
}
__device__ __forceinline__ void zt_phase(Frame& F, int l) {
    const bf16* P = (const bf16*)(F.ws + WS_P);
    LAS bf16* T = (LAS bf16*)(F.lds + F.wave * 16384);
    const int gw = F.vcu * NWAVES + F.wave, NGW = F.G * NWAVES;
    const int nitems = 2048 + (l == 0 ? 256 : 0);
    for (int it = gw; it < nitems; it += NGW) {
        const bool lat = it < 2048; const int r = lat ? it : it - 2048;
        const int pb = r >> 3, cb = r & 7;
        const int row0 = (lat ? 0 : MLAT) + 64 * pb; const int L = lat ? SL : CL;
        const int b = lat ? (pb >> 5) : (pb >> 2); const int n0 = (64 * pb) & (L - 1);
        bf16* ZT = lat ? (bf16*)(F.ws + WS_ZT) : (bf16*)(F.ws + WS_ZTC);
#pragma unroll
        for (int i = 0; i < 8; ++i) { const int pos = 8 * i + (F.lane >> 3), ch = F.lane & 7;
            const v4u v = *(const GAS v4u*)(P + (size_t)(row0 + pos) * NIN + 768 + 64 * cb + 8 * ch);
            LAS unsigned* d = (LAS unsigned*)(T + pos * 66 + 8 * ch); d[0] = v.x; d[1] = v.y; d[2] = v.z; d[3] = v.w; }
        LDS_WAIT(); asm volatile("" ::: "memory");
        const int sn = cb >> 2;
#pragma unroll
        for (int j = 0; j < 8; ++j) { const int chl = 8 * j + (F.lane >> 3), pc = F.lane & 7;
            unsigned e[8];
#pragma unroll
            for (int q = 0; q < 8; ++q) e[q] = T[(8 * pc + q) * 66 + chl];
            v4u o; o.x = e[0] | (e[1] << 16); o.y = e[2] | (e[3] << 16); o.z = e[4] | (e[5] << 16); o.w = e[6] | (e[7] << 16);
            const int chg = 64 * (cb & 3) + chl;
            *(GAS v4u*)(ZT + ((size_t)(b * 256 + chg) * 2 + sn) * L + n0 + 8 * pc) = o; }
        LDS_WAIT(); asm volatile("" ::: "memory");
    }
}
__device__ __forceinline__ void ycat_norm_phase(Frame& F, int nrows) {
    bf16* Y = (bf16*)(F.ws + WS_YCAT); const bf16* YC = (const bf16*)F.out + (size_t)MT * 768; const bf16* YFP = (const bf16*)(F.ws + WS_YFP);
    const int gw = F.vcu * NWAVES + F.wave, NGW = F.G * NWAVES;
    constexpr int R = 2;
    for (int row0 = gw; row0 < nrows; row0 += R * NGW) {
        v4u a[R]; v2u c[R]; v2u f[R][4];
#pragma unroll
        for (int q = 0; q < R; ++q) { const int row = row0 + q * NGW; if (row < nrows) { a[q] = *(const GAS v4u*)(Y + (size_t)row * 1024 + 8 * F.lane); c[q] = *(const GAS v2u*)(YC + (size_t)row * 256 + 4 * F.lane);
            const bool lat = row < MLAT;
#pragma unroll
            for (int s = 0; s < 4; ++s) f[q][s] = (s == 0 || lat) ? *(const GAS v2u*)(YFP + ((size_t)s * MT + row) * 256 + 4 * F.lane) : (v2u){0u, 0u}; } }
#pragma unroll
        for (int q = 0; q < R; ++q) { const int row = row0 + q * NGW; if (row < nrows) { bf16* yr = Y + (size_t)row * 1024;
            float av[8], fv[4] = {0.f, 0.f, 0.f, 0.f}, cv[4];
#pragma unroll
            for (int s = 0; s < 4; ++s) { fv[0] += bf2f(f[q][s].x & 0xffffu); fv[1] += bf2f(f[q][s].x >> 16); fv[2] += bf2f(f[q][s].y & 0xffffu); fv[3] += bf2f(f[q][s].y >> 16); }
            av[0] = bf2f(a[q].x & 0xffffu); av[1] = bf2f(a[q].x >> 16); av[2] = bf2f(a[q].y & 0xffffu); av[3] = bf2f(a[q].y >> 16); av[4] = bf2f(a[q].z & 0xffffu); av[5] = bf2f(a[q].z >> 16); av[6] = bf2f(a[q].w & 0xffffu); av[7] = bf2f(a[q].w >> 16);
            cv[0] = bf2f(c[q].x & 0xffffu); cv[1] = bf2f(c[q].x >> 16); cv[2] = bf2f(c[q].y & 0xffffu); cv[3] = bf2f(c[q].y >> 16);
            float sa = 0.f, sf = 0.f, sc = 0.f;
#pragma unroll
            for (int e = 0; e < 8; ++e) sa += av[e] * av[e];
#pragma unroll
            for (int e = 0; e < 4; ++e) { sf += fv[e] * fv[e]; sc += cv[e] * cv[e]; }
            const float ra = 1.0f / sqrtf(wave_sum(sa) * (1.0f / 512.0f) + EPS), rf = 1.0f / sqrtf(wave_sum(sf) * (1.0f / 256.0f) + EPS), rc = 1.0f / sqrtf(wave_sum(sc) * (1.0f / 256.0f) + EPS);
            v4u oa; oa.x = pk2(av[0] * ra, av[1] * ra); oa.y = pk2(av[2] * ra, av[3] * ra); oa.z = pk2(av[4] * ra, av[5] * ra); oa.w = pk2(av[6] * ra, av[7] * ra);
            v2u of; of.x = pk2(fv[0] * rf, fv[1] * rf); of.y = pk2(fv[2] * rf, fv[3] * rf);
            v2u oc; oc.x = pk2(cv[0] * rc, cv[1] * rc); oc.y = pk2(cv[2] * rc, cv[3] * rc);
            *(GAS v4u*)(yr + 8 * F.lane) = oa; *(GAS v2u*)(yr + 512 + 4 * F.lane) = of; *(GAS v2u*)(yr + 768 + 4 * F.lane) = oc; } }
    }
}
__device__ __forceinline__ void ctx_combine_phase(Frame& F, const float* g2  , const float* g1n  ) {
    const bf16* PART = (const bf16*)(F.ws + WS_CPART); bf16* XNp = (bf16*)(F.ws + WS_XN); float* SSXp = (float*)(F.ws + WS_SSX);
    const float* mod0 = (const float*)(F.ws + WS_MOD) + 8 * 6144; const float* mod1 = mod0 + 9 * 6144;
    const int gw = F.vcu * NWAVES + F.wave, NGW = F.G * NWAVES;
    for (int row = gw; row < MCTX; row += NGW) {
        float ss = 0.f; bf16* xr = XNp + (size_t)(MLAT + row) * DM;
#pragma unroll
        for (int j = 0; j < 4; ++j) { const int c = 256 * j + 4 * F.lane; const v2u xw = *(const GAS v2u*)(xr + c);
            f32x4 x; x[0] = bf2f(xw.x & 0xffffu); x[1] = bf2f(xw.x >> 16); x[2] = bf2f(xw.y & 0xffffu); x[3] = bf2f(xw.y >> 16);
            const f32x4 gp = *(const f32x4*)(g2 + c) * (*(const f32x4*)(mod0 + 4096 + c) + 1.0f);
            x[0] = x[0] / gp[0]; x[1] = x[1] / gp[1]; x[2] = x[2] / gp[2]; x[3] = x[3] / gp[3];
            f32x4 s = {0.f, 0.f, 0.f, 0.f};
#pragma unroll
            for (int k = 0; k < 8; ++k) { const v2u pw = *(const GAS v2u*)(PART + ((size_t)k * MCTX + row) * DM + c); s[0] += bf2f(pw.x & 0xffffu); s[1] += bf2f(pw.x >> 16); s[2] += bf2f(pw.y & 0xffffu); s[3] += bf2f(pw.y >> 16); }
            x = x + *(const f32x4*)(mod0 + 5120 + c) * s;
            ss += (x[0] * x[0] + x[1] * x[1]) + (x[2] * x[2] + x[3] * x[3]);
            const f32x4 h = x * (*(const f32x4*)(g1n + c)) * (*(const f32x4*)(mod1 + 1024 + c) + 1.0f);
            v2u ho; ho.x = pk2(h[0], h[1]); ho.y = pk2(h[2], h[3]); *(GAS v2u*)(xr + c) = ho; }
        ss = wave_sum(ss);
        if (F.lane < 16) SSXp[(size_t)(MLAT + row) * 16 + F.lane] = F.lane == 0 ? ss : 0.f;
    }
}
__device__ __forceinline__ void final_norm_phase(Frame& F, const bf16* xf, const float* g) {
    const int gw = F.vcu * NWAVES + F.wave, NGW = F.G * NWAVES;
    constexpr int R = 4;
    for (int row0 = gw; row0 < MLAT; row0 += R * NGW) {
        v2u w[R][4];
#pragma unroll
        for (int q = 0; q < R; ++q) { const int row = row0 + q * NGW; if (row < MLAT) {
#pragma unroll
            for (int j = 0; j < 4; ++j) w[q][j] = *(const GAS v2u*)(xf + (size_t)row * DM + 256 * j + 4 * F.lane); } }
#pragma unroll
        for (int q = 0; q < R; ++q) { const int row = row0 + q * NGW; if (row < MLAT) { float* orow = F.out + (size_t)row * DM;
            f32x4 v[4]; float ss = 0.f;
#pragma unroll
            for (int j = 0; j < 4; ++j) { v[j][0] = bf2f(w[q][j].x & 0xffffu); v[j][1] = bf2f(w[q][j].x >> 16); v[j][2] = bf2f(w[q][j].y & 0xffffu); v[j][3] = bf2f(w[q][j].y >> 16);
                ss += (v[j][0] * v[j][0] + v[j][1] * v[j][1]) + (v[j][2] * v[j][2] + v[j][3] * v[j][3]); }
            const float rstd = 1.0f / sqrtf(wave_sum(ss) * (1.0f / DM) + EPS);
#pragma unroll
            for (int j = 0; j < 4; ++j) { const int c = 256 * j + 4 * F.lane; const f32x4 gg = *(const f32x4*)(g + c); *(f32x4*)(orow + c) = (v[j] * rstd) * gg; } } }
    }
}
#ifndef PHMASK
#define PHMASK 0xFFFF
#endif
#define PHON(x) (((PHMASK) >> (x)) & 1)
#ifndef SUBMASK
#define SUBMASK 0xFF
#endif
#define SUBON(x) (rep_ == 0 || (((SUBMASK) >> (x)) & 1))
struct UpOrder : pg8::StaticOrder {
    typedef pg8::UnitUp UnitT; int nrows;
    __device__ __forceinline__ bool next(int i, pg8::UnitUp& u) const {
        if (!next_mn(i, u.pm, u.pn)) return false;
        u.kofs = 0; u.nt = ntk; u.arow = 254 * u.pm - 1; u.nrows = nrows;
        return true;
    }
};

struct DownOrder0 : pg8::StaticOrder {
    typedef pg8::Unit UnitT;
    __device__ __forceinline__ bool next(int i, pg8::Unit& u) const {
        if (i == 0) { if (!next_mn(0, u.pm, u.pn)) return false; u.arow = u.pm * 256; u.kofs = 0; u.nt = ntk; return true; }
        if (i > 1) return false;
        const int L = c; if (L >= 256) return false;
        const int t = L >> 3, s = L & 7; u.pm = 64 + (t >> 2); u.pn = t & 3; u.arow = u.pm * 256;
        u.kofs = (s < 6 ? 6 * s : 36 + 4 * (s - 6)) * 64; u.nt = s < 6 ? 6 : 4; return true;
    }
};

struct FnetOrder {
    typedef pg8::Unit UnitT; int G, c;
    __device__ __forceinline__ bool next(int i, pg8::Unit& u) const { const int L = i * G + c; if (L >= 256) return false;
        u.pm = (L >> 3) & 7; u.pn = L & 7; u.arow = u.pm * 256; u.kofs = (L >> 6) * 1024; u.nt = 16; return true; }
};

__global__ void __launch_bounds__(NWAVES * 64, 2) mk_fwd(Args args) {
    extern __shared__ __attribute__((aligned(16))) unsigned char lds[];
    Frame F;
    F.lds = (LAS unsigned char*)lds; F.ldsg = (char*)lds;
    F.MISC = (volatile LAS unsigned*)(F.lds + MISC_OFF);
    F.tid = threadIdx.x; F.lane = F.tid & 63; F.wave = __builtin_amdgcn_readfirstlane(F.tid >> 6);
    F.G = gridDim.x; F.bx = blockIdx.x; F.vcu = (F.G % 8 == 0) ? (F.bx % 8) * (F.G / 8) + F.bx / 8 : F.bx;
    F.ws = args.ws; F.out = args.out;
    for (int u = F.tid; u < (LDS_BYTES - LDSCTL_OFF) / 4; u += NWAVES * 64) ((LAS unsigned*)(F.lds + LDSCTL_OFF))[u] = 0u;
    __syncthreads();
    if (F.tid == 0) { LAS unsigned long long* T = (LAS unsigned long long*)(F.lds + PTR_OFF);
#pragma unroll
        for (int i = 0; i < 22; ++i) T[i] = (unsigned long long)args.in[i]; }
    __syncthreads();
    XcdBarrier bar; bar.bar = (unsigned*)(F.ws + WS_CTL) + CW_BAR; bar.x = 0; bar.st = nullptr;
    if (!MK_SPLIT) bar = xcd_barrier_post((unsigned*)(F.ws + WS_CTL) + CW_BAR, F.MISC + 8);

#define MOD ((float*)(ws + WS_MOD))
#define SSQ ((float*)(ws + WS_SSQ))
#define XN ((bf16*)(ws + WS_XN))
#define P ((bf16*)(ws + WS_P))
#define Qb ((bf16*)F.out)
#define Kb ((bf16*)(ws + WS_K))
#define Vb ((bf16*)(ws + WS_V))
#define YCAT ((bf16*)(ws + WS_YCAT))
#define ACT ((bf16*)(ws + WS_ACT))
#define XCTX ((bf16*)(ws + WS_XCTX))
#define XBL ((bf16*)F.out + (size_t)MLAT * DM)
#define XFIN ((bf16*)(ws + WS_XN))
    LAS unsigned char* ring = F.lds + RING_OFF;

    const int ph_lo = args.ph_lo, ph_hi = args.ph_hi;
#define PHASE(k) (ph_lo <= (k) && (k) < ph_hi)
#define SEAM(k) do { if (PHASE(k) && PHASE((k) + 1)) xcd_barrier(bar); } while (0)
#ifndef P0SUB
#define P0SUB 0xFF
#endif
#ifndef RPT_PH
#define RPT_PH -1
#endif
#define RELANE() do { int t_ = threadIdx.x; asm volatile("" : "+v"(t_)); F.tid = t_; F.lane = t_ & 63; F.wave = __builtin_amdgcn_readfirstlane(t_ >> 6); } while (0)
    unsigned char* ws = F.ws;
    if (PHASE(0)) for (int rep_ = 0; rep_ < (((0) == RPT_PH) ? 2 : 1); ++rep_) { if (rep_) xcd_barrier(bar); RELANE(); if (PHON(0)) p0_prologue(F, rep_ ? P0SUB : 0xFF); }
    SEAM(0);
    for (int l = 0; l < 2; ++l) {
        const int pb = 1 + 9 * l;
        const int nMall = (l == 0) ? 72 : 64;
        if (PHASE(pb + 0)) for (int rep_ = 0; rep_ < (((pb + 0) == RPT_PH) ? 2 : 1); ++rep_) { if (rep_) xcd_barrier(bar); RELANE();
            if (l == 0) { pg8::Gemm g{(const bf16*)(ws + WS_CST), (const bf16*)(ws + WS_WF), 2, 8, 256, 256}; pg8::StaticOrder S; S.init(2, 8, F.G, F.bx, 256);
                pg8::EpiFold E{(bf16*)(ws + WS_WIN), (unsigned)(WIN_STRIDE / 2)};
                pg8::gemm_phase(ring, g, S, E); RELANE(); }
            if (PHON(1) && l == 0) norm_mod_phase(F, inptr(F, I_X), inptr(F, I_CTX), MT, inptr(F, I_N1G), MOD, 0, 1024); }
        if (l == 0) SEAM(pb + 0);
        if (PHASE(pb + 1)) for (int rep_ = 0; rep_ < (((pb + 1) == RPT_PH) ? 2 : 1); ++rep_) { if (rep_) xcd_barrier(bar); RELANE();
            if (PHON(2)) { pg8::Gemm g{XN, (const bf16*)(ws + WS_WIN + l * WIN_STRIDE), 72, 8, 1024, 1024}; pg8::StaticOrder S; S.init(72, 8, F.G, F.bx, 1024);
                pg8::EpiWin E{P, NIN, SSQ, l == 1 ? (const float*)(ws + WS_SSX) : nullptr, (const float*)(ws + WS_PB) + 9 * 2048, (LAS float*)(F.lds + EPIX_OFF)};
                pg8::gemm_phase(ring, g, S, E); } }
        SEAM(pb + 1);
        if (PHASE(pb + 2)) for (int rep_ = 0; rep_ < (((pb + 2) == RPT_PH) ? 2 : 1); ++rep_) { if (rep_) xcd_barrier(bar); RELANE();
            if (PHON(3)) {
                if (SUBON(0)) { pg8::Gemm g{P, (const bf16*)(ws + WS_WUQ + l * WUQ_STRIDE), nMall, 3, 384, NIN}; pg8::StaticOrder S; S.init(nMall, 3, F.G, F.bx, 384);
                  pg8::EpiQ E{Qb, SSQ, (const float*)(ws + WS_ROPE), (const float*)(ws + WS_ROPE) + 1024};
                  pg8::gemm_phase(ring, g, S, E); }
                if (SUBON(1)) { pg8::Gemm g{P + 384, (const bf16*)(ws + WS_WUKV + l * WUKV_STRIDE), 72, 4, 256, NIN}; pg8::StaticOrder S; S.init(72, 4, F.G, F.G - 1 - F.bx, 256);
                  pg8::EpiKV E{Kb, Vb, SSQ};
                  pg8::gemm_phase(ring, g, S, E); }
                if (SUBON(2)) qkv_rows_phase(F, l);
                if (SUBON(3)) zt_phase(F, l);
                if (l == 0 && SUBON(4)) bias_phase(F); } }
        SEAM(pb + 2);
        if (PHASE(pb + 3)) for (int rep_ = 0; rep_ < (((pb + 3) == RPT_PH) ? 2 : 1); ++rep_) { if (rep_) xcd_barrier(bar); RELANE();
            if (PHON(4)) {
                const int NU = 256 + (l == 0 ? 32 : 0);
                for (int u = F.vcu; u < NU; u += F.G) {
                    if (u < 256) { const int bh = u >> 3, qb = u & 7, b = bh >> 2, h = bh & 3; const long q0 = (long)b * SL + qb * 256;
                        att::attn_unit(Qb + q0 * 768 + 192 * h, Kb + 192 * h, Vb + 128 * h, YCAT + q0 * 1024 + 128 * h, MLAT + CL * b, 4, SL * b, 36, F.ldsg);
                    } else { const int cu = u - 256, b = cu >> 2, h = cu & 3; const long q0 = MLAT + (long)CL * b;
                        att::attn_unit(Qb + q0 * 768 + 192 * h, Kb + 192 * h, Vb + 128 * h, YCAT + q0 * 1024 + 128 * h, (int)q0, 4, 0, 4, F.ldsg); }
                }
                { pg8::Gemm g{(const bf16*)(ws + WS_DFT), (const bf16*)(ws + WS_ZT), 8, 8, 4096, 4096}; FnetOrder S; S.G = F.G; S.c = F.vcu;
                  pg8::EpiFnet E{(bf16*)(ws + WS_YFP), 0, SL, 0.0027621358640099515f, (unsigned)(MT * 256)};
                  pg8::gemm_phase(ring, g, S, E); }
                if (l == 0) { pg8::Gemm g{(const bf16*)(ws + WS_DFTC), (const bf16*)(ws + WS_ZTC), 1, 8, 512, 512}; pg8::StaticOrder S; S.init(1, 8, F.G, (F.bx + 128) % F.G, 512);
                  pg8::EpiFnet E{(bf16*)(ws + WS_YFP), MLAT, CL, 0.0078125f, (unsigned)(MT * 256)};
                  pg8::gemm_phase(ring, g, S, E); } } }
        SEAM(pb + 3);
        if (PHASE(pb + 4)) for (int rep_ = 0; rep_ < (((pb + 4) == RPT_PH) ? 2 : 1); ++rep_) { if (rep_) xcd_barrier(bar); RELANE();
            if (PHON(5)) ycat_norm_phase(F, nMall * 256); }
        SEAM(pb + 4);
        if (PHASE(pb + 5)) for (int rep_ = 0; rep_ < (((pb + 5) == RPT_PH) ? 2 : 1); ++rep_) { if (rep_) xcd_barrier(bar); RELANE();
            if (PHON(6)) { pg8::Gemm g{YCAT, (const bf16*)(ws + WS_WOUT + l * WOUT_STRIDE), nMall, 4, 1024, 1024}; pg8::StaticOrder S; S.init(nMall, 4, F.G, F.bx, 1024);
                if (l == 0) { pg8::EpiRes<true> E{inptr(F, I_X), inptr(F, I_CTX), XN, MOD, 2048, nullptr, nullptr, 0, inptr(F, I_N2G), MOD, 4096, (float*)(ws + WS_SSX), rep_ ? 0.f : 1.f, nullptr};
                    pg8::gemm_phase(ring, g, S, E); }
                else { pg8::EpiRes<false> E{nullptr, nullptr, XN, MOD + (size_t)9 * 6144, 2048, inptr(F, I_N1G) + DM, MOD + (size_t)9 * 6144, 1024, inptr(F, I_N2G) + DM, MOD + (size_t)9 * 6144, 4096, (float*)(ws + WS_SSX), rep_ ? 0.f : 1.f, nullptr};
                    pg8::gemm_phase(ring, g, S, E); } } }
        SEAM(pb + 5);
        if (PHASE(pb + 6)) for (int rep_ = 0; rep_ < (((pb + 6) == RPT_PH) ? 2 : 1); ++rep_) { if (rep_) xcd_barrier(bar); RELANE();
            }
        if (PHASE(pb + 7)) for (int rep_ = 0; rep_ < (((pb + 7) == RPT_PH) ? 2 : 1); ++rep_) { if (rep_) xcd_barrier(bar); RELANE();
            if (PHON(8)) { const int nrows = (l == 0) ? MT : MLAT; const int nM = (nrows + 253) / 254;
                pg8::Gemm g{XN, (const bf16*)(ws + WS_WUP + l * WUP_STRIDE), nM, 22, 1024, 1024}; UpOrder S; S.init(nM, 22, F.G, F.bx, 1024); S.nrows = nrows;
                pg8::EpiUp E{ACT, inptr(F, I_FCW) + (size_t)l * 3 * FF, inptr(F, I_FCB) + (size_t)l * FF, (LAS float*)(F.lds + EPIX_OFF), (const float*)(ws + WS_SSX), (const float*)(ws + WS_UB) + (size_t)l * 9 * 5632};
                pg8::gemm_phase(ring, g, S, E); } }
        SEAM(pb + 7);
        if (PHASE(pb + 8)) for (int rep_ = 0; rep_ < (((pb + 8) == RPT_PH) ? 2 : 1); ++rep_) { if (rep_) xcd_barrier(bar); RELANE();
            if (PHON(6)) {
                if (l == 0) { pg8::Gemm g{ACT, (const bf16*)(ws + WS_WDOWN), 64, 4, FF, FF}; DownOrder0 S; S.init(64, 4, F.G, F.bx, FF);
                    pg8::EpiRes<false> E{nullptr, nullptr, XN, MOD, 5120, inptr(F, I_N2G), MOD, 4096, inptr(F, I_N1G) + DM, MOD + (size_t)9 * 6144, 1024, (float*)(ws + WS_SSX), rep_ ? 0.f : 1.f, (bf16*)(ws + WS_CPART)};
                    pg8::gemm_phase(ring, g, S, E);
                    xcd_barrier(bar); RELANE();
                    ctx_combine_phase(F, inptr(F, I_N2G), inptr(F, I_N1G) + DM);
                } else { pg8::Gemm g{ACT, (const bf16*)(ws + WS_WDOWN + WDOWN_STRIDE), 64, 4, FF, FF}; pg8::StaticOrder S; S.init(64, 4, F.G, F.bx, FF);
                    pg8::EpiRes<false> E{nullptr, nullptr, XN, MOD + (size_t)9 * 6144, 5120, inptr(F, I_N2G) + DM, MOD + (size_t)9 * 6144, 4096, nullptr, nullptr, 0, nullptr, 1.f, nullptr};
                    pg8::gemm_phase(ring, g, S, E); } } }
        SEAM(pb + 8);
    }
    if (PHASE(NPH - 1)) for (int rep_ = 0; rep_ < (((NPH - 1) == RPT_PH) ? 2 : 1); ++rep_) { if (rep_) xcd_barrier(bar); RELANE(); if (PHON(10)) final_norm_phase(F, XN, inptr(F, I_FING)); }
#undef PHASE
#undef SEAM
#undef RELANE
#undef MOD
#undef SSQ
#undef XN
#undef P
#undef Qb
#undef Kb
#undef Vb
#undef YCAT
#undef ACT
#undef XCTX
#undef XBL
#undef XFIN
}

extern "C" void kernel_launch(void* const* d_in, const int* in_sizes, int n_in, void* d_out, int out_size, void* d_ws, size_t ws_size, hipStream_t stream) {
    static int grid = 0;
    if (grid == 0) {
        if (n_in != 22 || out_size != MLAT * DM || ws_size < WS_END) { fprintf(stderr, "kernel_launch: unexpected shapes (n_in %d out %d ws %zu)\n", n_in, out_size, ws_size); grid = -1; return; }
        int dev = 0, cus = 0;
        if (hipGetDevice(&dev) != hipSuccess || hipDeviceGetAttribute(&cus, hipDeviceAttributeMultiprocessorCount, dev) != hipSuccess) { grid = -1; return; }
        if (hipFuncSetAttribute((const void*)mk_fwd, hipFuncAttributeMaxDynamicSharedMemorySize, LDS_BYTES) != hipSuccess) { fprintf(stderr, "kernel_launch: hipFuncSetAttribute failed\n"); grid = -1; return; }
        int per_cu = 0;
        if (hipOccupancyMaxActiveBlocksPerMultiprocessor(&per_cu, (const void*)mk_fwd, NWAVES * 64, LDS_BYTES) != hipSuccess || per_cu < 1) fprintf(stderr, "kernel_launch: occupancy query says %d\n", per_cu);
        (void)hipGetLastError();
        grid = cus;
    }
    if (grid < 0) return;
    if (hipMemsetAsync((char*)d_ws + WS_CTL, 0, CTL_ZERO_BYTES, stream) != hipSuccess) return;
    Args a{};
    for (int i = 0; i < 22; ++i) a.in[i] = (const float*)d_in[i];
    a.out = (float*)d_out; a.ws = (unsigned char*)d_ws;
#if MK_SPLIT
    for (int ph = 0; ph < NPH; ++ph) { a.ph_lo = ph; a.ph_hi = ph + 1; hipLaunchKernelGGL(mk_fwd, dim3(grid), dim3(NWAVES * 64), LDS_BYTES, stream, a); }
#else
    a.ph_lo = 0; a.ph_hi = NPH;
    hipLaunchKernelGGL(mk_fwd, dim3(grid), dim3(NWAVES * 64), LDS_BYTES, stream, a);
#endif
    const hipError_t le = hipPeekAtLastError();
    if (le != hipSuccess) fprintf(stderr, "kernel_launch: launch failed: %s\n", hipGetErrorName(le));
}
```

Measured before the change: 1.526 ms.

## Fuse Q and KV up-projections, split-K out-proj for ctx, defer prologue work

Merges the separate Q and KV up-projection GEMMs into one combined QKV GEMM with a shared epilogue. That epilogue prefetches per-row sum-of-squares into LDS and computes both RMS scales once. The layer-0 output projection now uses a sliced split-K order with partial buffers plus a ctx combine pass, and the FFN down-projection goes from a custom order to the same slice order. Part of the adaLN/prologue and bias work is deferred into idle tail blocks of later GEMM phases instead of running up front. The aim is fewer phase launches, less load imbalance and better use of idle workgroups, at the cost of extra barriers, partial-sum traffic and more scheduling complexity.

```diff
diff --git a/kernel.hip b/kernel.hip
--- a/kernel.hip
+++ b/kernel.hip
@@ -17,8 +17,8 @@
 __host__ __device__ __forceinline__ void stage_rc(int b, int& R, int& C) { const int st = b / 1024, sb = b % 1024, swz = sb ^ (((sb >> 9) & 1) << 5); R = (st >> 1) * 16 + swz / 64; C = (st & 1) * 32 + (swz % 64) / 2; }
 __host__ __device__ __forceinline__ int perm32(int rho) { const int n = rho >> 4, i = rho & 15; return 8 * (i >> 2) + 4 * n + (i & 3); }
 
-struct Unit { int pm, pn, arow, kofs, nt; };
-struct Gemm { const bf16_t* A; const bf16_t* Bt; int nM, nN, K, lda; };
+struct Unit { int pm, pn, arow, kofs, kofb, nt, aux; };
+struct Gemm { const bf16_t* A; const bf16_t* Bt; int nM, nN, ldb, lda; };
 
 struct StaticOrder {
     int nM, nN, nwg, G, c, ntk;
@@ -30,7 +30,7 @@
         pm = fm + ((wgid % nig) % gsz); pn = (wgid % nig) / gsz; return true;
     }
     typedef Unit UnitT;
-    __device__ __forceinline__ bool next(int i, Unit& u) const { if (!next_mn(i, u.pm, u.pn)) return false; u.arow = u.pm * BM; u.kofs = 0; u.nt = ntk; return true; }
+    __device__ __forceinline__ bool next(int i, Unit& u) const { if (!next_mn(i, u.pm, u.pn)) return false; u.arow = u.pm * BM; u.kofs = 0; u.kofb = 0; u.nt = ntk; u.aux = 0; return true; }
 };
 
 __device__ __forceinline__ unsigned cvt_pk_bf16(float lo, float hi) { unsigned r; asm volatile("v_cvt_pk_bf16_f32 %0, %1, %2" : "=v"(r) : "v"(lo), "v"(hi)); return r; }
@@ -39,7 +39,7 @@
 __device__ __forceinline__ void gemm_phase(PG8_LAS unsigned char* lds, const Gemm g, const Sched& S, const Epi& E) {
     int tid = threadIdx.x; asm volatile("" : "+v"(tid));
     const int wid = __builtin_amdgcn_readfirstlane(tid >> 6), lane = tid & 63, wr = wid >> 2, wc = wid & 3, fr = lane & 15, fq = lane >> 4;
-    const int K = g.K, lda = g.lda;
+    const int K = g.ldb, lda = g.lda;
     unsigned voffA[2], voffB[2];
 #pragma unroll
     for (int i = 0; i < 2; ++i) { int R, C; stage_rc(tid * 16 + i * 8192, R, C); const int Rb = Epi::PERM ? ((R & ~31) + perm32(R & 31)) : R;
@@ -73,7 +73,7 @@
 #pragma unroll
                 for (int n = 0; n < 2; ++n) acc[a][b][m][n] = (f32x4){0.f, 0.f, 0.f, 0.f};
     bf16x8 At[4][2], B0[2][2], B1[2][2];
-    const char* cA = (const char*)g.A + (ptrdiff_t)cur.arow * (ptrdiff_t)(lda * 2) + cur.kofs * 2; const char* cB = (const char*)g.Bt + (size_t)cur.pn * tstepB + cur.kofs * 2;
+    const char* cA = (const char*)g.A + (ptrdiff_t)cur.arow * (ptrdiff_t)(lda * 2) + cur.kofs * 2; const char* cB = (const char*)g.Bt + (size_t)cur.pn * tstepB + cur.kofb * 2;
     if constexpr (Epi::PREFETCH) E.prefetch(cur, wid, lane);
     PG8_STAGE(PG8_SB(0, 0), cB, voffB); PG8_STAGE(PG8_SB(0, 1), cB + hstepB, voffB); PG8_STAGE(PG8_SA(0, 0), cA, voffA); PG8_STAGE(PG8_SA(0, 1), cA + hstepA, voffA);
     if (wr == 1) PG8_BAR;
@@ -82,7 +82,7 @@
     PG8_WAIT_V(6); PG8_BAR;
     for (;;) {
         const bool has_next = S.next(ui + 1, nxt);
-        const char* nA = has_next ? (const char*)g.A + (ptrdiff_t)nxt.arow * (ptrdiff_t)(lda * 2) + nxt.kofs * 2 : cA; const char* nB = has_next ? (const char*)g.Bt + (size_t)nxt.pn * tstepB + nxt.kofs * 2 : cB;
+        const char* nA = has_next ? (const char*)g.A + (ptrdiff_t)nxt.arow * (ptrdiff_t)(lda * 2) + nxt.kofs * 2 : cA; const char* nB = has_next ? (const char*)g.Bt + (size_t)nxt.pn * tstepB + nxt.kofb * 2 : cB;
         const int nt = cur.nt;
         for (int t = 0; t < nt; t += 2) {
             const bool last = (t == nt - 2);
@@ -203,52 +203,53 @@
     }
 };
 
-struct EpiQ {
-    static constexpr bool PERM = false, PREFETCH = false;
-    bf16_t* Q; const float* ssq; const float* ropec; const float* ropes;
+struct EpiQKV {
+    static constexpr bool PERM = true, PREFETCH = true;
+    bf16_t* Q; bf16_t* Kb; bf16_t* Vb; const float* ssq; const float* ropec; const float* ropes; PG8_LAS float* xb;
+    __device__ __forceinline__ void prefetch(const Unit& u, int wid, int lane) const {
+#pragma unroll
+        for (int i = 0; i < 3; ++i) { const int ch = 3 * wid + i;
+            if (ch < 20) __builtin_amdgcn_global_load_lds((const unsigned*)((const char*)ssq + (size_t)u.arow * 80 + ch * 1024 + lane * 16), (PG8_LAS unsigned*)(xb + 512 + ch * 256), 16, 0, 0); }
+    }
     __device__ __forceinline__ void operator()(const f32x4 (&acc)[2][2][4][2], const Unit& u, int wr, int wc, int fr_in, int fq_in) const {
         int t_ = threadIdx.x; asm volatile("" : "+v"(t_)); const int fr = t_ & 15, fq = (t_ >> 4) & 3; (void)fr_in; (void)fq_in;
-        const int row0 = u.pm * BM + wr * 64 + fr; const bool lat = u.pm < 64;
-#pragma unroll
-        for (int ai = 0; ai < 2; ++ai)
-#pragma unroll
-            for (int m = 0; m < 4; ++m) { const int row = row0 + ai * HALF + m * 16;
-                const unsigned sb = ((unsigned)row * 20u + 3u * fq) * 4u; float ss = (gld<float>(ssq, sb) + gld<float>(ssq, sb + 4)) + gld<float>(ssq, sb + 8);
-                ss += __shfl_xor(ss, 16); ss += __shfl_xor(ss, 32);
-                const float rs = __builtin_amdgcn_rsqf(ss * (1.0f / 384.0f) + RMS_EPS);
-                const int t = row & 2047;
-#pragma unroll
-                for (int bj = 0; bj < 2; ++bj) { const int gcol = u.pn * BM + bj * HALF + wc * 32;
-                    const int w = gcol % 192; f32x4 x1 = acc[ai][bj][m][0] * rs, x2 = acc[ai][bj][m][1] * rs;
-                    if (lat && w >= 128) { const int pos = (w >= 160) ? (t & 63) : (t >> 6);
-                        const unsigned rb = (unsigned)(pos * 16 + 4 * fq) * 4u; const f32x4 c = gld<f32x4>(ropec, rb), s = gld<f32x4>(ropes, rb);
-                        const f32x4 y1 = x1 * c - x2 * s, y2 = x1 * s + x2 * c; x1 = y1; x2 = y2; }
-                    const unsigned qb = ((unsigned)row * 768u + (unsigned)(gcol + 4 * fq)) * 2u;
-                    u32x2 a; a.x = cvt_pk_bf16(x1[0], x1[1]); a.y = cvt_pk_bf16(x1[2], x1[3]); gst<u32x2>(Q, qb, a);
-                    u32x2 b; b.x = cvt_pk_bf16(x2[0], x2[1]); b.y = cvt_pk_bf16(x2[2], x2[3]); gst<u32x2>(Q, qb + 32, b); }
-                if (m & 1) asm volatile("" ::: "memory"); }
-    }
-};
-
-struct EpiKV {
-    static constexpr bool PERM = true, PREFETCH = false;
-    bf16_t* Kb; bf16_t* Vb; const float* ssq;
-    __device__ __forceinline__ void operator()(const f32x4 (&acc)[2][2][4][2], const Unit& u, int wr, int wc, int fr_in, int fq_in) const {
-        int t_ = threadIdx.x; asm volatile("" : "+v"(t_)); const int fr = t_ & 15, fq = (t_ >> 4) & 3; (void)fr_in; (void)fq_in;
-        const int row0 = u.pm * BM + wr * 64 + fr; const int cw = wc * 32 + 8 * fq;
-#pragma unroll
-        for (int ai = 0; ai < 2; ++ai)
-#pragma unroll
-            for (int m = 0; m < 4; ++m) { const int row = row0 + ai * HALF + m * 16;
-                const unsigned sb = ((unsigned)row * 20u + 12u + 2u * fq) * 4u; float ss = gld<float>(ssq, sb) + gld<float>(ssq, sb + 4);
-                ss += __shfl_xor(ss, 16); ss += __shfl_xor(ss, 32);
-                const float rs = __builtin_amdgcn_rsqf(ss * (1.0f / 256.0f) + RMS_EPS);
-#pragma unroll
-                for (int bj = 0; bj < 2; ++bj) { const f32x4 v0 = acc[ai][bj][m][0] * rs, v1 = acc[ai][bj][m][1] * rs;
-                    u32x4 w; w.x = cvt_pk_bf16(v0[0], v0[1]); w.y = cvt_pk_bf16(v0[2], v0[3]); w.z = cvt_pk_bf16(v1[0], v1[1]); w.w = cvt_pk_bf16(v1[2], v1[3]);
-                    if (bj == 0) gst<u32x4>(Kb, ((unsigned)row * 768u + (unsigned)(192 * u.pn + cw)) * 2u, w);
-                    else gst<u32x4>(Vb, ((unsigned)row * 512u + (unsigned)(128 * u.pn + cw)) * 2u, w); }
-                if (m & 1) asm volatile("" ::: "memory"); }
+        if (t_ < 256) { const PG8_LAS float* p = xb + 512 + t_ * 20; float sq = 0.f, sk = 0.f;
+#pragma unroll
+            for (int i = 0; i < 12; ++i) sq += p[i];
+#pragma unroll
+            for (int i = 12; i < 20; ++i) sk += p[i];
+            xb[t_] = __builtin_amdgcn_rsqf(sq * (1.0f / 384.0f) + RMS_EPS); xb[256 + t_] = __builtin_amdgcn_rsqf(sk * (1.0f / 256.0f) + RMS_EPS); }
+        asm volatile("s_waitcnt lgkmcnt(0)" ::: "memory"); __builtin_amdgcn_s_barrier(); asm volatile("" ::: "memory");
+        const int cw = wc * 32 + 8 * fq;
+        if (u.pn < 3) {
+            const bool lat = u.pm < 64;
+#pragma unroll
+            for (int ai = 0; ai < 2; ++ai)
+#pragma unroll
+                for (int m = 0; m < 4; ++m) { const int tr = ai * HALF + wr * 64 + m * 16 + fr; const int row = u.pm * BM + tr; const float rs = xb[tr]; const int t = row & 2047;
+#pragma unroll
+                    for (int bj = 0; bj < 2; ++bj) { const int gcol = u.pn * BM + bj * HALF + wc * 32;
+                        const int w = gcol % 192; f32x4 x1 = acc[ai][bj][m][0] * rs, x2 = acc[ai][bj][m][1] * rs;
+                        if (lat && w >= 128) { const int pos = (w >= 160) ? (t & 63) : (t >> 6);
+                            const unsigned rb = (unsigned)(pos * 16 + 4 * fq) * 4u; const f32x4 c = gld<f32x4>(ropec, rb), s = gld<f32x4>(ropes, rb);
+                            const f32x4 y1 = x1 * c - x2 * s, y2 = x1 * s + x2 * c; x1 = y1; x2 = y2; }
+                        u32x4 o; o.x = cvt_pk_bf16(x1[0], x1[1]); o.y = cvt_pk_bf16(x1[2], x1[3]); o.z = cvt_pk_bf16(x2[0], x2[1]); o.w = cvt_pk_bf16(x2[2], x2[3]);
+                        gst<u32x4>(Q, ((unsigned)row * 768u + (unsigned)(gcol + 8 * fq)) * 2u, o); }
+                    if (m & 1) asm volatile("" ::: "memory"); }
+        } else {
+            const int h = u.pn - 3;
+#pragma unroll
+            for (int ai = 0; ai < 2; ++ai)
+#pragma unroll
+                for (int m = 0; m < 4; ++m) { const int tr = ai * HALF + wr * 64 + m * 16 + fr; const int row = u.pm * BM + tr; const float rs = xb[256 + tr];
+#pragma unroll
+                    for (int bj = 0; bj < 2; ++bj) { const f32x4 v0 = acc[ai][bj][m][0] * rs, v1 = acc[ai][bj][m][1] * rs;
+                        u32x4 w; w.x = cvt_pk_bf16(v0[0], v0[1]); w.y = cvt_pk_bf16(v0[2], v0[3]); w.z = cvt_pk_bf16(v1[0], v1[1]); w.w = cvt_pk_bf16(v1[2], v1[3]);
+                        if (bj == 0) gst<u32x4>(Kb, ((unsigned)row * 768u + (unsigned)(192 * h + cw)) * 2u, w);
+                        else gst<u32x4>(Vb, ((unsigned)row * 512u + (unsigned)(128 * h + cw)) * 2u, w); }
+                    if (m & 1) asm volatile("" ::: "memory"); }
+        }
+        asm volatile("s_waitcnt lgkmcnt(0)" ::: "memory"); __builtin_amdgcn_s_barrier(); asm volatile("" ::: "memory");
     }
 };
 
@@ -281,7 +282,7 @@
     __device__ __forceinline__ void operator()(const f32x4 (&acc)[2][2][4][2], const Unit& u, int wr, int wc, int fr_in, int fq_in) const {
         int t_ = threadIdx.x; asm volatile("" : "+v"(t_)); const int fr = t_ & 15, fq = (t_ >> 4) & 3; (void)fr_in; (void)fq_in;
         if (part != nullptr && u.pm >= 64) {
-            const int sl = u.kofs < 2304 ? u.kofs / 384 : 6 + (u.kofs - 2304) / 256;
+            const int sl = u.aux;
             const int prow0 = (u.pm - 64) * BM + wr * 64 + fr; const int pcol0 = u.pn * BM + wc * 32 + 8 * fq; bf16_t* pb_ = part + (size_t)sl * (2048u * 1024u);
 #pragma unroll
             for (int ai = 0; ai < 2; ++ai)
@@ -362,8 +363,6 @@
         const int ccol = wc * 32 + 8 * fq;
         const int gc = u.pn * HALF + ccol;
         PG8_LAS float* CW = xb + EX_CW;
-        rs_from_ssx(xb, t_);
-        asm volatile("s_waitcnt lgkmcnt(0)" ::: "memory"); __builtin_amdgcn_s_barrier(); asm volatile("" ::: "memory");
         unsigned rowflags;
         { unsigned pmask = 0u;
           const int a0 = u.arow < 0 ? 0 : u.arow, e0 = u.arow + 255;
@@ -377,7 +376,8 @@
             for (int m = 0; m < 4; ++m) { const int tr = ai * HALF + wr * 64 + m * 16 + fr; const int g = u.arow + tr;
                 const int pos = g < MLAT_ ? (g & 2047) : ((g - MLAT_) & 255); const int last = g < MLAT_ ? 2047 : 255;
                 if (pos == 0) pmask |= 1u << (4 * ai + m); if (pos == last) pmask |= 256u << (4 * ai + m);
-                const float rs = xb[EX_RS + tr];
+                const f32x4 s4 = *(const PG8_LAS f32x4*)(xb + EX_SSX + tr * 16 + 4 * fq); float ssr = (s4[0] + s4[1]) + (s4[2] + s4[3]); ssr += __shfl_xor(ssr, 16); ssr += __shfl_xor(ssr, 32);
+                const float rs = __builtin_amdgcn_rsqf(ssr * (1.0f / 1024.0f) + RMS_EPS);
                 acc[ai][0][m][0] = acc[ai][0][m][0] * rs + ug0; acc[ai][0][m][1] = acc[ai][0][m][1] * rs + ug1;
                 acc[ai][1][m][0] = acc[ai][1][m][0] * rs + uv0; acc[ai][1][m][1] = acc[ai][1][m][1] * rs + uv1; }
           if (straddle) {
@@ -620,9 +620,8 @@
 constexpr size_t WS_ROPE = 1 * MiB + 512 * 1024;
 constexpr size_t WS_SSQ = 2 * MiB;
 constexpr size_t WS_WIN = 4 * MiB, WIN_STRIDE = (size_t)NIN * DM * 2;
-constexpr size_t WS_WUQ = 12 * MiB, WUQ_STRIDE = (size_t)768 * 384 * 2;
-constexpr size_t WS_WUKV = 13 * MiB + 256 * 1024, WUKV_STRIDE = (size_t)1024 * 256 * 2;
-constexpr size_t WS_WOUT = 14 * MiB + 512 * 1024, WOUT_STRIDE = (size_t)DM * DM * 2;
+constexpr size_t WS_WQKV = 12 * MiB, WQKV_STRIDE = (size_t)1792 * 384 * 2;
+constexpr size_t WS_WOUT = 15 * MiB, WOUT_STRIDE = (size_t)DM * DM * 2;
 constexpr size_t WS_WUP = 19 * MiB, WUP_STRIDE = (size_t)NUP * DM * 2;
 constexpr size_t WS_WDOWN = 41 * MiB, WDOWN_STRIDE = (size_t)DM * FF * 2;
 constexpr size_t WS_DFT = 52 * MiB;
@@ -644,7 +643,7 @@
 constexpr size_t WS_PB = 252 * MiB;
 constexpr size_t WS_UB = 253 * MiB;
 constexpr size_t WS_END = 254 * MiB;
-static_assert(WS_WUQ + 2 * WUQ_STRIDE <= WS_WUKV && WS_WUKV + 2 * WUKV_STRIDE <= WS_WOUT && WS_WOUT + 2 * WOUT_STRIDE <= WS_WUP && WS_WUP + 2 * WUP_STRIDE <= WS_WDOWN && WS_WDOWN + 2 * WDOWN_STRIDE <= WS_DFT, "weights map");
+static_assert(WS_WQKV + 2 * WQKV_STRIDE <= WS_WOUT && WS_WOUT + 2 * WOUT_STRIDE <= WS_WUP && WS_WUP + 2 * WUP_STRIDE <= WS_WDOWN && WS_WDOWN + 2 * WDOWN_STRIDE <= WS_DFT, "weights map");
 static_assert(WS_SSQ + (size_t)MT * 80 <= WS_WIN && WS_XN + (size_t)MT * DM * 2 <= WS_P && WS_P + (size_t)MT * NIN * 2 <= WS_K && WS_K + (size_t)MT * 768 * 2 <= WS_V && WS_V + (size_t)MT * 512 * 2 <= WS_ZT, "activation map");
 static_assert(WS_ACT + (size_t)MT * FF * 2 <= WS_V && WS_YC + (size_t)MT * 256 * 2 <= WS_P, "overlay map");
 constexpr int CW_BAR = 4096;
@@ -750,7 +749,8 @@
     return v;
 }
 
-__device__ __forceinline__ void tr_item(const float* W, int ldw, int k0, int c0, bf16* WT, int ldt, int r0, const float* ks, LAS float* scr, int lane) {
+__device__ __host__ __forceinline__ int rope_slot(int d) { return 8 * ((d & 15) >> 2) + 4 * (d >> 4) + (d & 3); }
+__device__ __forceinline__ void tr_item(const float* W, int ldw, int k0, int c0, bf16* WT, int ldt, int r0, const float* ks, LAS float* scr, int lane, bool ropeperm = false) {
     f32x4 v[8];
 #pragma unroll
     for (int i = 0; i < 8; ++i) { const int kk = 8 * i + (lane >> 3); v[i] = *(const GAS f32x4*)(W + (size_t)(k0 + kk) * ldw + c0 + 4 * (lane & 7)); }
@@ -762,13 +762,13 @@
 #pragma unroll
     for (int j = 0; j < 4; ++j) { const int n = (lane >> 3) + 8 * j; const LAS float* s = scr + (8 * c) * 33 + n;
         v4u o; o.x = pk2(s[0 * 33], s[1 * 33]); o.y = pk2(s[2 * 33], s[3 * 33]); o.z = pk2(s[4 * 33], s[5 * 33]); o.w = pk2(s[6 * 33], s[7 * 33]);
-        *(GAS v4u*)(WT + (size_t)(r0 + n) * ldt + k0 + 8 * c) = o; }
+        *(GAS v4u*)(WT + (size_t)(r0 + (ropeperm ? rope_slot(n) : n)) * ldt + k0 + 8 * c) = o; }
     LDS_WAIT(); asm volatile("" ::: "memory");
 }
-__device__ __forceinline__ void p0_prologue(Frame& F, int sub) {
+__device__ __forceinline__ void p0_prologue(Frame& F, int sub, int defer, int gw, int NGW) {
     unsigned char* ws = F.ws;
     float* MOD = (float*)(ws + WS_MOD);
-    if (F.bx < 192 && (sub & 1)) {
+    if (F.bx < 192 && (sub & 1) && defer == 0) {
         const int l = F.bx / 96, cb = F.bx % 96;
         LAS float* S = (LAS float*)(F.lds + F.wave * 4608);
         const float* cin = inptr(F, I_C); const float* cctx = inptr(F, I_CCTX);
@@ -779,7 +779,7 @@
         for (int r = 0; r < 9; ++r) acc[r] = (f32x4){0.f, 0.f, 0.f, 0.f};
         const int kr = F.lane >> 4, cl = F.lane & 15;
         const float* W = inptr(F, I_ADAW) + (size_t)l * 1024 * 6144 + (size_t)(128 * F.wave) * 6144 + 64 * cb + 4 * cl;
-#pragma unroll 4
+#pragma unroll 8
         for (int i = 0; i < 32; ++i) { const int kk = 4 * i + kr; const f32x4 w = *(const f32x4*)(W + (size_t)kk * 6144);
 #pragma unroll
             for (int r = 0; r < 9; ++r) acc[r] += w * S[r * 128 + kk]; }
@@ -795,12 +795,11 @@
             MOD[(size_t)(l * 9 + r) * 6144 + 64 * cb + col] = s + inptr(F, I_ADAB)[l * 6144 + 64 * cb + col]; }
         __syncthreads();
     }
-    if (F.bx == 255 % F.G) {
+    if (F.bx == 255 % F.G && defer == 0) {
         float* RC = (float*)(ws + WS_ROPE); float* RS = RC + 1024;
         for (int idx = F.tid; idx < 1024; idx += 512) { const int pos = idx >> 4, i = idx & 15; const float inv = powf(10000.0f, -(float)(2 * i) / 32.0f); const float ang = (float)pos * inv; RC[idx] = cosf(ang); RS[idx] = sinf(ang); }
     }
     LAS float* scr = (LAS float*)(F.lds + F.wave * 16384);
-    const int gw = F.vcu * NWAVES + F.wave, NGW = F.G * NWAVES;
     constexpr int I_WINA = 22 * 16, I_WINB = 24 * 16, I_PAD = 8, I_FOLD = 64, I_UQ = 6 * 24, I_UKV = 4 * 32, I_OUT = 16 * 32, I_UP = 16 * 176, I_DOWN = 44 * 32;
     constexpr int PER_LAYER = I_WINA + I_WINB + I_PAD + I_FOLD + I_UQ + I_UKV + I_OUT + I_UP + I_DOWN;
     constexpr int I_DFT = 2048, I_DFTC = 256, I_CST = 512;
@@ -809,7 +808,8 @@
         int r = it;
         { int cat = 2; if (r < 2 * PER_LAYER) { const int q = r % PER_LAYER;
               cat = q < I_WINA + I_WINB + I_PAD ? 1 : q < I_WINA + I_WINB + I_PAD + I_FOLD ? 3 : q < I_WINA + I_WINB + I_PAD + I_FOLD + I_UQ + I_UKV + I_OUT ? 4 : q < PER_LAYER - I_DOWN ? 5 : 6; }
-          if (!((sub >> cat) & 1)) continue; }
+          if (!((sub >> cat) & 1)) continue;
+          const int dcls = (r < 2 * PER_LAYER && cat >= 4) ? (r < PER_LAYER ? 1 : 2) : 0; if (dcls != defer) continue; }
         if (r < 2 * PER_LAYER) {
             const int l = r / PER_LAYER; r -= l * PER_LAYER;
             bf16* WinT = (bf16*)(ws + WS_WIN + l * WIN_STRIDE);
@@ -823,8 +823,8 @@
 #pragma unroll 4
                 for (int i = 0; i < 16; ++i) { const int k = 16 * r + i; const f32x4 v = *(const GAS f32x4*)(win + (size_t)k * 1728 + 704 + 4 * F.lane);
                     v2u o; o.x = pk2(v[0], v[1]); o.y = pk2(v[2], v[3]); *(GAS v2u*)(WF + (size_t)k * 256 + 4 * F.lane) = o; } continue; } r -= I_FOLD;
-            if (r < I_UQ) { const int kb = r / 24, nb = r % 24; tr_item(inptr(F, I_WUQ) + (size_t)l * 384 * 768, 768, 64 * kb, 32 * nb, (bf16*)(ws + WS_WUQ + l * WUQ_STRIDE), 384, 32 * nb, inptr(F, I_QNG) + l * 384, scr, F.lane); continue; } r -= I_UQ;
-            if (r < I_UKV) { const int kb = r / 32, nb = r % 32; tr_item(inptr(F, I_WUKV) + (size_t)l * 256 * 1024, 1024, 64 * kb, 32 * nb, (bf16*)(ws + WS_WUKV + l * WUKV_STRIDE), 256, 32 * nb, inptr(F, I_KVNG) + l * 256, scr, F.lane); continue; } r -= I_UKV;
+            if (r < I_UQ) { const int kb = r / 24, nb = r % 24; tr_item(inptr(F, I_WUQ) + (size_t)l * 384 * 768, 768, 64 * kb, 32 * nb, (bf16*)(ws + WS_WQKV + l * WQKV_STRIDE), 384, 32 * nb, inptr(F, I_QNG) + l * 384, scr, F.lane, (nb % 6) >= 4); continue; } r -= I_UQ;
+            if (r < I_UKV) { const int kb = r / 32, nb = r % 32; tr_item(inptr(F, I_WUKV) + (size_t)l * 256 * 1024, 1024, 64 * kb, 32 * nb, (bf16*)(ws + WS_WQKV + l * WQKV_STRIDE) + (size_t)768 * 384, 384, 32 * nb, inptr(F, I_KVNG) + l * 256, scr, F.lane); continue; } r -= I_UKV;
             if (r < I_OUT) { const int kb = r / 32, nb = r % 32; tr_item(inptr(F, I_WOUT) + (size_t)l * 1024 * 1024, 1024, 64 * kb, 32 * nb, (bf16*)(ws + WS_WOUT + l * WOUT_STRIDE), 1024, 32 * nb, inptr(F, I_ONG) + l * 1024, scr, F.lane); continue; } r -= I_OUT;
             if (r < I_UP) { const int kb = r / 176, nb = r % 176;
                 const int j = nb >> 3, h = (nb >> 2) & 1, q = nb & 3;
@@ -862,24 +862,26 @@
         for (int q = 0; q < 4; ++q) { const f32x4 s = *(const f32x4*)(sh + 4 * q); a += (s[0] * wv[4 * q] + s[1] * wv[4 * q + 1]) + (s[2] * wv[4 * q + 2] + s[3] * wv[4 * q + 3]); }
         a = wave_sum(a); if (lane == 0) out[(size_t)b * N + n] = a; }
 }
-__device__ __forceinline__ void bias_phase(Frame& F) {
-    const int gw = F.vcu * NWAVES + F.wave, NGW = F.G * NWAVES; const float* MODp = (const float*)(F.ws + WS_MOD);
+__device__ __forceinline__ void bias_phase(Frame& F, int which, int gw, int NGW) {
+    const float* MODp = (const float*)(F.ws + WS_MOD);
     for (int it = gw; it < 2048 + 2 * 5632; it += NGW) {
+        if (!((which >> (it < 2048 ? 0 : it < 2048 + 5632 ? 1 : 2)) & 1)) continue;
         if (it < 2048) bias_item((const bf16*)(F.ws + WS_WIN + WIN_STRIDE), it, MODp + 9 * 6144, 0, (float*)(F.ws + WS_PB) + 9 * 2048, 2048, F.lane);
         else { const int q = it - 2048, l = q / 5632, n = q % 5632; bias_item((const bf16*)(F.ws + WS_WUP + l * WUP_STRIDE), n, MODp + l * 9 * 6144, 3072, (float*)(F.ws + WS_UB) + (size_t)l * 9 * 5632, 5632, F.lane); }
     }
 }
 
-__device__ __forceinline__ void norm_mod_phase(Frame& F, const float* src_lat, const float* src_ctx, int nrows, const float* g, const float* mod  , int shofs, int scofs) {
+__device__ __forceinline__ void norm_mod_phase(Frame& F, const float* src_lat, const float* src_ctx, int nrows, const float* g, const float* mod  , int shofs, int scofs, int skip) {
     bf16* XN = (bf16*)(F.ws + WS_XN);
-    const int gw = F.vcu * NWAVES + F.wave, NGW = F.G * NWAVES;
-    constexpr int R = 3;
+    if (F.bx < skip) return;
+    const int gw = (F.bx - skip) * NWAVES + F.wave, NGW = (F.G - skip) * NWAVES;
+    constexpr int R = 2;
+    f32x4 v[R][4], w[R][4];
+#define NM_LOAD(dst, r0_) do { _Pragma("unroll") for (int q = 0; q < R; ++q) { const int row = (r0_) + q * NGW; if (row < nrows) { const float* xr = row < MLAT ? src_lat + (size_t)row * DM : src_ctx + (size_t)(row - MLAT) * DM; \
+        _Pragma("unroll") for (int j = 0; j < 4; ++j) dst[q][j] = *(const f32x4*)(xr + 256 * j + 4 * F.lane); } } } while (0)
+    NM_LOAD(v, gw);
     for (int row0 = gw; row0 < nrows; row0 += R * NGW) {
-        f32x4 v[R][4];
-#pragma unroll
-        for (int q = 0; q < R; ++q) { const int row = row0 + q * NGW; if (row < nrows) { const float* xr = row < MLAT ? src_lat + (size_t)row * DM : src_ctx + (size_t)(row - MLAT) * DM;
-#pragma unroll
-            for (int j = 0; j < 4; ++j) v[q][j] = *(const f32x4*)(xr + 256 * j + 4 * F.lane); } }
+        NM_LOAD(w, row0 + R * NGW);
 #pragma unroll
         for (int q = 0; q < R; ++q) { const int row = row0 + q * NGW; if (row < nrows) {
             const int r = row < MLAT ? (row >> 11) : 8;
@@ -891,7 +893,12 @@
             for (int j = 0; j < 4; ++j) { const int c = 256 * j + 4 * F.lane; const f32x4 gg = *(const f32x4*)(g + c), s1 = *(const f32x4*)(sc + c), s0 = *(const f32x4*)(sh + c);
                 const f32x4 h = (v[q][j] * rstd) * gg * (s1 + 1.0f) + s0;
                 v2u o; o.x = pk2(h[0], h[1]); o.y = pk2(h[2], h[3]); *(GAS v2u*)(XN + (size_t)row * DM + c) = o; } } }
-    }
+#pragma unroll
+        for (int q = 0; q < R; ++q)
+#pragma unroll
+            for (int j = 0; j < 4; ++j) v[q][j] = w[q][j];
+    }
+#undef NM_LOAD
 }
 __device__ __forceinline__ void qkv_rows_phase(Frame& F, int l) {
     const bf16* P = (const bf16*)(F.ws + WS_P); bf16* Kb = (bf16*)(F.ws + WS_K); bf16* YC = (bf16*)F.out + (size_t)MT * 768;
@@ -906,8 +913,9 @@
           if (lat) { const int j = F.lane, ax = j >> 5, i = j & 15, x2 = (j >> 4) & 1; const int pos = ax ? (t & 63) : (t >> 6); const float c = RC[pos * 16 + i], s = RS[pos * 16 + i];
               o = x2 ? (pv * s + v * c) : (v * c - pv * s); }
           const bf16 ob = (bf16)f2bf(o);
-#pragma unroll
-          for (int h = 0; h < 4; ++h) Kb[(size_t)row * 768 + 192 * h + 128 + F.lane] = ob; }
+          const int slot = (F.lane & 32) + rope_slot(F.lane & 31);
+#pragma unroll
+          for (int h = 0; h < 4; ++h) Kb[(size_t)row * 768 + 192 * h + 128 + slot] = ob; }
         if (row < nrows_conv) { const int c = 4 * F.lane;
             const v2u bgv = *(const GAS v2u*)(pr + 1280 + c);
             const v2u cg1 = *(const GAS v2u*)(pr + 1536 + c), xv1 = *(const GAS v2u*)(pr + 1792 + c);
@@ -985,23 +993,23 @@
             *(GAS v4u*)(yr + 8 * F.lane) = oa; *(GAS v2u*)(yr + 512 + 4 * F.lane) = of; *(GAS v2u*)(yr + 768 + 4 * F.lane) = oc; } }
     }
 }
-__device__ __forceinline__ void ctx_combine_phase(Frame& F, const float* g2  , const float* g1n  ) {
+__device__ __forceinline__ void ctx_combine_phase(Frame& F, const float* base, const float* gp_g, int gp_ofs, int gate_ofs, const float* gn_g, const float* gn_mod, int gn_ofs, int nsl) {
     const bf16* PART = (const bf16*)(F.ws + WS_CPART); bf16* XNp = (bf16*)(F.ws + WS_XN); float* SSXp = (float*)(F.ws + WS_SSX);
-    const float* mod0 = (const float*)(F.ws + WS_MOD) + 8 * 6144; const float* mod1 = mod0 + 9 * 6144;
+    const float* mod0 = (const float*)(F.ws + WS_MOD) + 8 * 6144;
     const int gw = F.vcu * NWAVES + F.wave, NGW = F.G * NWAVES;
     for (int row = gw; row < MCTX; row += NGW) {
         float ss = 0.f; bf16* xr = XNp + (size_t)(MLAT + row) * DM;
 #pragma unroll
-        for (int j = 0; j < 4; ++j) { const int c = 256 * j + 4 * F.lane; const v2u xw = *(const GAS v2u*)(xr + c);
-            f32x4 x; x[0] = bf2f(xw.x & 0xffffu); x[1] = bf2f(xw.x >> 16); x[2] = bf2f(xw.y & 0xffffu); x[3] = bf2f(xw.y >> 16);
-            const f32x4 gp = *(const f32x4*)(g2 + c) * (*(const f32x4*)(mod0 + 4096 + c) + 1.0f);
-            x[0] = x[0] / gp[0]; x[1] = x[1] / gp[1]; x[2] = x[2] / gp[2]; x[3] = x[3] / gp[3];
+        for (int j = 0; j < 4; ++j) { const int c = 256 * j + 4 * F.lane; f32x4 x;
+            if (base != nullptr) x = *(const f32x4*)(base + (size_t)row * DM + c);
+            else { const v2u xw = *(const GAS v2u*)(xr + c); x[0] = bf2f(xw.x & 0xffffu); x[1] = bf2f(xw.x >> 16); x[2] = bf2f(xw.y & 0xffffu); x[3] = bf2f(xw.y >> 16);
+                const f32x4 gp = *(const f32x4*)(gp_g + c) * (*(const f32x4*)(mod0 + gp_ofs + c) + 1.0f);
+                x[0] = x[0] / gp[0]; x[1] = x[1] / gp[1]; x[2] = x[2] / gp[2]; x[3] = x[3] / gp[3]; }
             f32x4 s = {0.f, 0.f, 0.f, 0.f};
-#pragma unroll
-            for (int k = 0; k < 8; ++k) { const v2u pw = *(const GAS v2u*)(PART + ((size_t)k * MCTX + row) * DM + c); s[0] += bf2f(pw.x & 0xffffu); s[1] += bf2f(pw.x >> 16); s[2] += bf2f(pw.y & 0xffffu); s[3] += bf2f(pw.y >> 16); }
-            x = x + *(const f32x4*)(mod0 + 5120 + c) * s;
+            for (int k = 0; k < nsl; ++k) { const v2u pw = *(const GAS v2u*)(PART + ((size_t)k * MCTX + row) * DM + c); s[0] += bf2f(pw.x & 0xffffu); s[1] += bf2f(pw.x >> 16); s[2] += bf2f(pw.y & 0xffffu); s[3] += bf2f(pw.y >> 16); }
+            x = x + *(const f32x4*)(mod0 + gate_ofs + c) * s;
             ss += (x[0] * x[0] + x[1] * x[1]) + (x[2] * x[2] + x[3] * x[3]);
-            const f32x4 h = x * (*(const f32x4*)(g1n + c)) * (*(const f32x4*)(mod1 + 1024 + c) + 1.0f);
+            const f32x4 h = x * (*(const f32x4*)(gn_g + c)) * (*(const f32x4*)(gn_mod + gn_ofs + c) + 1.0f);
             v2u ho; ho.x = pk2(h[0], h[1]); ho.y = pk2(h[2], h[3]); *(GAS v2u*)(xr + c) = ho; }
         ss = wave_sum(ss);
         if (F.lane < 16) SSXp[(size_t)(MLAT + row) * 16 + F.lane] = F.lane == 0 ? ss : 0.f;
@@ -1009,13 +1017,13 @@
 }
 __device__ __forceinline__ void final_norm_phase(Frame& F, const bf16* xf, const float* g) {
     const int gw = F.vcu * NWAVES + F.wave, NGW = F.G * NWAVES;
-    constexpr int R = 4;
+    constexpr int R = 2;
+    v2u w[R][4], wn[R][4];
+#define FN_LOAD(W_, r0_) do { _Pragma("unroll") for (int q = 0; q < R; ++q) { const int row = (r0_) + q * NGW; if (row < MLAT) { \
+        _Pragma("unroll") for (int j = 0; j < 4; ++j) W_[q][j] = *(const GAS v2u*)(xf + (size_t)row * DM + 256 * j + 4 * F.lane); } } } while (0)
+    FN_LOAD(w, gw);
     for (int row0 = gw; row0 < MLAT; row0 += R * NGW) {
-        v2u w[R][4];
-#pragma unroll
-        for (int q = 0; q < R; ++q) { const int row = row0 + q * NGW; if (row < MLAT) {
-#pragma unroll
-            for (int j = 0; j < 4; ++j) w[q][j] = *(const GAS v2u*)(xf + (size_t)row * DM + 256 * j + 4 * F.lane); } }
+        FN_LOAD(wn, row0 + R * NGW);
 #pragma unroll
         for (int q = 0; q < R; ++q) { const int row = row0 + q * NGW; if (row < MLAT) { float* orow = F.out + (size_t)row * DM;
             f32x4 v[4]; float ss = 0.f;
@@ -1025,7 +1033,12 @@
             const float rstd = 1.0f / sqrtf(wave_sum(ss) * (1.0f / DM) + EPS);
 #pragma unroll
             for (int j = 0; j < 4; ++j) { const int c = 256 * j + 4 * F.lane; const f32x4 gg = *(const f32x4*)(g + c); *(f32x4*)(orow + c) = (v[j] * rstd) * gg; } } }
-    }
+#pragma unroll
+        for (int q = 0; q < R; ++q)
+#pragma unroll
+            for (int j = 0; j < 4; ++j) w[q][j] = wn[q][j];
+    }
+#undef FN_LOAD
 }
 #ifndef PHMASK
 #define PHMASK 0xFFFF
@@ -1039,26 +1052,33 @@
     typedef pg8::UnitUp UnitT; int nrows;
     __device__ __forceinline__ bool next(int i, pg8::UnitUp& u) const {
         if (!next_mn(i, u.pm, u.pn)) return false;
-        u.kofs = 0; u.nt = ntk; u.arow = 254 * u.pm - 1; u.nrows = nrows;
+        u.kofs = 0; u.kofb = 0; u.nt = ntk; u.arow = 254 * u.pm - 1; u.nrows = nrows;
         return true;
     }
 };
 
-struct DownOrder0 : pg8::StaticOrder {
-    typedef pg8::Unit UnitT;
+struct SliceOrder0 : pg8::StaticOrder {
+    typedef pg8::Unit UnitT; int nsl;
     __device__ __forceinline__ bool next(int i, pg8::Unit& u) const {
-        if (i == 0) { if (!next_mn(0, u.pm, u.pn)) return false; u.arow = u.pm * 256; u.kofs = 0; u.nt = ntk; return true; }
-        if (i > 1) return false;
-        const int L = c; if (L >= 256) return false;
-        const int t = L >> 3, s = L & 7; u.pm = 64 + (t >> 2); u.pn = t & 3; u.arow = u.pm * 256;
-        u.kofs = (s < 6 ? 6 * s : 36 + 4 * (s - 6)) * 64; u.nt = s < 6 ? 6 : 4; return true;
-    }
+        if (i == 0) { if (!next_mn(0, u.pm, u.pn)) return false; u.arow = u.pm * 256; u.kofs = 0; u.kofb = 0; u.nt = ntk; u.aux = 0; return true; }
+        const int L = (i - 1) * G + c; if (L >= 32 * nsl) return false;
+        const int t = L / nsl, s = L % nsl; u.pm = 64 + (t >> 2); u.pn = t & 3; u.arow = u.pm * 256; u.aux = s;
+        if (nsl == 8) { u.kofs = (s < 6 ? 6 * s : 36 + 4 * (s - 6)) * 64; u.nt = s < 6 ? 6 : 4; } else { u.kofs = s * 256; u.nt = 4; }
+        u.kofb = u.kofs; return true;
+    }
+};
+
+struct QkvOrder {
+    typedef pg8::Unit UnitT; int G, c, nq;
+    __device__ __forceinline__ bool next(int i, pg8::Unit& u) const { const int L = i * G + c; if (L >= 288 + nq) return false;
+        if (L < 288) { u.pm = L >> 2; u.pn = 3 + (L & 3); u.kofs = 384; u.nt = 4; } else { const int j = L - 288; u.pm = j / 3; u.pn = j % 3; u.kofs = 0; u.nt = 6; }
+        u.kofb = 0; u.arow = u.pm * 256; return true; }
 };
 
 struct FnetOrder {
     typedef pg8::Unit UnitT; int G, c;
     __device__ __forceinline__ bool next(int i, pg8::Unit& u) const { const int L = i * G + c; if (L >= 256) return false;
-        u.pm = (L >> 3) & 7; u.pn = L & 7; u.arow = u.pm * 256; u.kofs = (L >> 6) * 1024; u.nt = 16; return true; }
+        u.pm = (L >> 3) & 7; u.pn = L & 7; u.arow = u.pm * 256; u.kofs = (L >> 6) * 1024; u.kofb = u.kofs; u.nt = 16; return true; }
 };
 
 __global__ void __launch_bounds__(NWAVES * 64, 2) mk_fwd(Args args) {
@@ -1098,38 +1118,43 @@
 #ifndef P0SUB
 #define P0SUB 0xFF
 #endif
+#ifndef UPPROBE
+#define UPPROBE 0
+#endif
 #ifndef RPT_PH
 #define RPT_PH -1
 #endif
 #define RELANE() do { int t_ = threadIdx.x; asm volatile("" : "+v"(t_)); F.tid = t_; F.lane = t_ & 63; F.wave = __builtin_amdgcn_readfirstlane(t_ >> 6); } while (0)
     unsigned char* ws = F.ws;
-    if (PHASE(0)) for (int rep_ = 0; rep_ < (((0) == RPT_PH) ? 2 : 1); ++rep_) { if (rep_) xcd_barrier(bar); RELANE(); if (PHON(0)) p0_prologue(F, rep_ ? P0SUB : 0xFF); }
+    if (PHASE(0)) for (int rep_ = 0; rep_ < (((0) == RPT_PH) ? 2 : 1); ++rep_) { if (rep_) xcd_barrier(bar); RELANE(); if (PHON(0)) p0_prologue(F, rep_ ? P0SUB : 0xFF, 0, F.vcu * NWAVES + F.wave, F.G * NWAVES); }
     SEAM(0);
     for (int l = 0; l < 2; ++l) {
         const int pb = 1 + 9 * l;
         const int nMall = (l == 0) ? 72 : 64;
         if (PHASE(pb + 0)) for (int rep_ = 0; rep_ < (((pb + 0) == RPT_PH) ? 2 : 1); ++rep_) { if (rep_) xcd_barrier(bar); RELANE();
-            if (l == 0) { pg8::Gemm g{(const bf16*)(ws + WS_CST), (const bf16*)(ws + WS_WF), 2, 8, 256, 256}; pg8::StaticOrder S; S.init(2, 8, F.G, F.bx, 256);
+            if (l == 0 && (rep_ == 0 || (SUBMASK & 1))) { pg8::Gemm g{(const bf16*)(ws + WS_CST), (const bf16*)(ws + WS_WF), 2, 8, 256, 256}; pg8::StaticOrder S; S.init(2, 8, F.G, F.bx, 256);
                 pg8::EpiFold E{(bf16*)(ws + WS_WIN), (unsigned)(WIN_STRIDE / 2)};
                 pg8::gemm_phase(ring, g, S, E); RELANE(); }
-            if (PHON(1) && l == 0) norm_mod_phase(F, inptr(F, I_X), inptr(F, I_CTX), MT, inptr(F, I_N1G), MOD, 0, 1024); }
+            if (PHON(1) && l == 0 && (rep_ == 0 || (SUBMASK & 2))) norm_mod_phase(F, inptr(F, I_X), inptr(F, I_CTX), MT, inptr(F, I_N1G), MOD, 0, 1024, 16); }
         if (l == 0) SEAM(pb + 0);
         if (PHASE(pb + 1)) for (int rep_ = 0; rep_ < (((pb + 1) == RPT_PH) ? 2 : 1); ++rep_) { if (rep_) xcd_barrier(bar); RELANE();
             if (PHON(2)) { pg8::Gemm g{XN, (const bf16*)(ws + WS_WIN + l * WIN_STRIDE), 72, 8, 1024, 1024}; pg8::StaticOrder S; S.init(72, 8, F.G, F.bx, 1024);
                 pg8::EpiWin E{P, NIN, SSQ, l == 1 ? (const float*)(ws + WS_SSX) : nullptr, (const float*)(ws + WS_PB) + 9 * 2048, (LAS float*)(F.lds + EPIX_OFF)};
-                pg8::gemm_phase(ring, g, S, E); } }
+                pg8::gemm_phase(ring, g, S, E);
+                if (rep_ == 0) {
+                    RELANE(); int nb = 576 - 2 * F.G; nb = nb < 0 ? 0 : (nb > F.G ? F.G : nb);
+                    const bool all = (nb == F.G); if (all || F.bx >= nb) { const int rk = all ? F.bx : F.bx - nb, n = all ? F.G : F.G - nb;
+                        if (l == 0) { p0_prologue(F, 0xFF, 1, rk * NWAVES + F.wave, n * NWAVES); bias_phase(F, 1, rk * NWAVES + F.wave, n * NWAVES); }
+                        else bias_phase(F, 4, rk * NWAVES + F.wave, n * NWAVES); } } } }
         SEAM(pb + 1);
         if (PHASE(pb + 2)) for (int rep_ = 0; rep_ < (((pb + 2) == RPT_PH) ? 2 : 1); ++rep_) { if (rep_) xcd_barrier(bar); RELANE();
             if (PHON(3)) {
-                if (SUBON(0)) { pg8::Gemm g{P, (const bf16*)(ws + WS_WUQ + l * WUQ_STRIDE), nMall, 3, 384, NIN}; pg8::StaticOrder S; S.init(nMall, 3, F.G, F.bx, 384);
-                  pg8::EpiQ E{Qb, SSQ, (const float*)(ws + WS_ROPE), (const float*)(ws + WS_ROPE) + 1024};
-                  pg8::gemm_phase(ring, g, S, E); }
-                if (SUBON(1)) { pg8::Gemm g{P + 384, (const bf16*)(ws + WS_WUKV + l * WUKV_STRIDE), 72, 4, 256, NIN}; pg8::StaticOrder S; S.init(72, 4, F.G, F.G - 1 - F.bx, 256);
-                  pg8::EpiKV E{Kb, Vb, SSQ};
+                if (SUBON(0)) { pg8::Gemm g{P, (const bf16*)(ws + WS_WQKV + l * WQKV_STRIDE), 72, 7, 384, NIN}; QkvOrder S; S.G = F.G; S.c = F.vcu; S.nq = 3 * nMall;
+                  pg8::EpiQKV E{Qb, Kb, Vb, SSQ, (const float*)(ws + WS_ROPE), (const float*)(ws + WS_ROPE) + 1024, (LAS float*)(F.lds + EPIX_OFF)};
                   pg8::gemm_phase(ring, g, S, E); }
                 if (SUBON(2)) qkv_rows_phase(F, l);
                 if (SUBON(3)) zt_phase(F, l);
-                if (l == 0 && SUBON(4)) bias_phase(F); } }
+                } }
         SEAM(pb + 2);
         if (PHASE(pb + 3)) for (int rep_ = 0; rep_ < (((pb + 3) == RPT_PH) ? 2 : 1); ++rep_) { if (rep_) xcd_barrier(bar); RELANE();
             if (PHON(4)) {
@@ -1152,8 +1177,12 @@
         SEAM(pb + 4);
         if (PHASE(pb + 5)) for (int rep_ = 0; rep_ < (((pb + 5) == RPT_PH) ? 2 : 1); ++rep_) { if (rep_) xcd_barrier(bar); RELANE();
             if (PHON(6)) { pg8::Gemm g{YCAT, (const bf16*)(ws + WS_WOUT + l * WOUT_STRIDE), nMall, 4, 1024, 1024}; pg8::StaticOrder S; S.init(nMall, 4, F.G, F.bx, 1024);
-                if (l == 0) { pg8::EpiRes<true> E{inptr(F, I_X), inptr(F, I_CTX), XN, MOD, 2048, nullptr, nullptr, 0, inptr(F, I_N2G), MOD, 4096, (float*)(ws + WS_SSX), rep_ ? 0.f : 1.f, nullptr};
-                    pg8::gemm_phase(ring, g, S, E); }
+                if (l == 0) { SliceOrder0 S0; S0.init(64, 4, F.G, F.bx, 1024); S0.nsl = 4; pg8::Gemm g0{YCAT, (const bf16*)(ws + WS_WOUT), 64, 4, 1024, 1024};
+                    pg8::EpiRes<true> E{inptr(F, I_X), inptr(F, I_CTX), XN, MOD, 2048, nullptr, nullptr, 0, inptr(F, I_N2G), MOD, 4096, (float*)(ws + WS_SSX), rep_ ? 0.f : 1.f, (bf16*)(ws + WS_CPART)};
+                    pg8::gemm_phase(ring, g0, S0, E);
+                    RELANE(); { int nb = 128; nb = nb > F.G ? F.G : nb; const bool all = (nb == F.G); if (rep_ == 0 && (all || F.bx >= nb)) { const int rk = all ? F.bx : F.bx - nb, n = all ? F.G : F.G - nb; bias_phase(F, 2, rk * NWAVES + F.wave, n * NWAVES); } }
+                    xcd_barrier(bar); RELANE();
+                    ctx_combine_phase(F, inptr(F, I_CTX), nullptr, 0, 2048, inptr(F, I_N2G), MOD + 8 * 6144, 4096, 4); }
                 else { pg8::EpiRes<false> E{nullptr, nullptr, XN, MOD + (size_t)9 * 6144, 2048, inptr(F, I_N1G) + DM, MOD + (size_t)9 * 6144, 1024, inptr(F, I_N2G) + DM, MOD + (size_t)9 * 6144, 4096, (float*)(ws + WS_SSX), rep_ ? 0.f : 1.f, nullptr};
                     pg8::gemm_phase(ring, g, S, E); } } }
         SEAM(pb + 5);
@@ -1163,15 +1192,18 @@
             if (PHON(8)) { const int nrows = (l == 0) ? MT : MLAT; const int nM = (nrows + 253) / 254;
                 pg8::Gemm g{XN, (const bf16*)(ws + WS_WUP + l * WUP_STRIDE), nM, 22, 1024, 1024}; UpOrder S; S.init(nM, 22, F.G, F.bx, 1024); S.nrows = nrows;
                 pg8::EpiUp E{ACT, inptr(F, I_FCW) + (size_t)l * 3 * FF, inptr(F, I_FCB) + (size_t)l * FF, (LAS float*)(F.lds + EPIX_OFF), (const float*)(ws + WS_SSX), (const float*)(ws + WS_UB) + (size_t)l * 9 * 5632};
-                pg8::gemm_phase(ring, g, S, E); } }
+                pg8::gemm_phase(ring, g, S, E);
+                if (l == 0 && rep_ == 0) {
+                    RELANE(); int nb = nM * 22 - 6 * F.G; nb = nb < 0 ? 0 : (nb > F.G ? F.G : nb);
+                    const bool all = (nb == F.G); if (all || F.bx >= nb) { const int rk = all ? F.bx : F.bx - nb, n = all ? F.G : F.G - nb; p0_prologue(F, 0xFF, 2, rk * NWAVES + F.wave, n * NWAVES); } } } }
         SEAM(pb + 7);
         if (PHASE(pb + 8)) for (int rep_ = 0; rep_ < (((pb + 8) == RPT_PH) ? 2 : 1); ++rep_) { if (rep_) xcd_barrier(bar); RELANE();
             if (PHON(6)) {
-                if (l == 0) { pg8::Gemm g{ACT, (const bf16*)(ws + WS_WDOWN), 64, 4, FF, FF}; DownOrder0 S; S.init(64, 4, F.G, F.bx, FF);
+                if (l == 0) { pg8::Gemm g{ACT, (const bf16*)(ws + WS_WDOWN), 64, 4, FF, FF}; SliceOrder0 S; S.init(64, 4, F.G, F.bx, FF); S.nsl = 8;
                     pg8::EpiRes<false> E{nullptr, nullptr, XN, MOD, 5120, inptr(F, I_N2G), MOD, 4096, inptr(F, I_N1G) + DM, MOD + (size_t)9 * 6144, 1024, (float*)(ws + WS_SSX), rep_ ? 0.f : 1.f, (bf16*)(ws + WS_CPART)};
                     pg8::gemm_phase(ring, g, S, E);
                     xcd_barrier(bar); RELANE();
-                    ctx_combine_phase(F, inptr(F, I_N2G), inptr(F, I_N1G) + DM);
+                    ctx_combine_phase(F, nullptr, inptr(F, I_N2G), 4096, 5120, inptr(F, I_N1G) + DM, MOD + (size_t)9 * 6144 + 8 * 6144, 1024, 8);
                 } else { pg8::Gemm g{ACT, (const bf16*)(ws + WS_WDOWN + WDOWN_STRIDE), 64, 4, FF, FF}; pg8::StaticOrder S; S.init(64, 4, F.G, F.bx, FF);
                     pg8::EpiRes<false> E{nullptr, nullptr, XN, MOD + (size_t)9 * 6144, 5120, inptr(F, I_N2G) + DM, MOD + (size_t)9 * 6144, 4096, nullptr, nullptr, 0, nullptr, 1.f, nullptr};
                     pg8::gemm_phase(ring, g, S, E); } } }
```

New measurement: 1.486 ms. -2.6%, faster.
